# Optimization experiments

Hardware: AMD Instinct MI355X
Metric: run time of the kernel (lower is better)

Reference implementation:

```python
"""Hybrid conditioned decoder block: parallel RetNet retention + RWKV-7 time mixing, merged by per-channel sigmoid gates, followed by a SwiGLU FFN.

Inputs:  x (BATCH, SEQ, D_MODEL) float32 residual stream
         c (BATCH, D_MODEL) float32 per-sequence conditioning vector
         positions (BATCH, SEQ) int32 monotone token positions (used by the retention rotary)
         plus per-layer parameters stacked on a leading DEPTH axis.
Output:  (BATCH, SEQ, D_MODEL) float32.
"""
import jax, jax.numpy as jnp
from jax import lax

D_MODEL = 2048
BATCH = 2
SEQ = 4096
DEPTH = 1

RET_HEADS = 4
RET_QK_DIM = 256
RET_V_DIM = 256
RET_WIDTH = RET_HEADS * RET_QK_DIM
RET_CHUNK = 128
ROPE_BASE = 10000.0
RWKV_HEAD = 64
RWKV_WIDTH = 1024
RWKV_HEADS = RWKV_WIDTH // RWKV_HEAD
DECAY_LORA = 96
ICLR_LORA = 96
GATE_LORA = 256
FFN_HIDDEN = ((8 * D_MODEL // 3 + 255) // 256) * 256
N_BRANCH = 2
RET_COLS = 4 * RET_WIDTH
SHIFT_COLS = 3 * RWKV_WIDTH + DECAY_LORA + ICLR_LORA + GATE_LORA
GATE_COLS = N_BRANCH * D_MODEL
IN_COLS = RET_COLS + SHIFT_COLS + GATE_COLS
NORM_EPS = 1e-6
GN_EPS_RET = 1e-5
GN_EPS_RWKV = 64e-5


F32 = jnp.float32


def rms_norm(x, gain):
    xf = x.astype(F32)
    y = xf * lax.rsqrt(jnp.mean(xf * xf, axis=-1, keepdims=True) + NORM_EPS)
    return (y * gain.astype(F32)).astype(x.dtype)


def head_group_norm(y, eps):
    mu = jnp.mean(y, axis=-1, keepdims=True)
    var = jnp.mean(jnp.square(y - mu), axis=-1, keepdims=True)
    return (y - mu) * lax.rsqrt(var + eps)


def rotary(t, pos):
    half = t.shape[-1] // 2
    inv_freq = ROPE_BASE ** (-jnp.arange(half, dtype=F32) / half)
    ang = pos.astype(F32)[..., None] * inv_freq
    cos = jnp.cos(ang)[:, :, None, :]
    sin = jnp.sin(ang)[:, :, None, :]
    t1, t2 = t[..., :half], t[..., half:]
    return jnp.concatenate([t1 * cos - t2 * sin, t1 * sin + t2 * cos], axis=-1)


def retention_chunkwise(q, k, v, pos):
    """Causal multi-scale retention, chunkwise-recurrent form.
    q, k (B, S, H, dk), v (B, S, H, dv) float32 -> (B, S, H, dv)."""
    b, s, h, dk = q.shape
    dv = v.shape[-1]
    n = s // RET_CHUNK
    q = rotary(q, pos)
    k = rotary(k, pos) * (dk ** -0.5)

    def to_chunks(t):
        return t.reshape(b, n, RET_CHUNK, h, t.shape[-1]).transpose(0, 3, 1, 2, 4)

    qc, kc, vc = to_chunks(q), to_chunks(k), to_chunks(v)
    log_gamma = jnp.log(1.0 - 2.0 ** (-5.0 - jnp.arange(h, dtype=F32)))
    idx = jnp.arange(RET_CHUNK, dtype=F32)
    dist = idx[:, None] - idx[None, :]
    decay_intra = jnp.where(dist >= 0,
                            jnp.exp(log_gamma[:, None, None] * jnp.maximum(dist, 0.0)),
                            0.0)
    scores = jnp.einsum('bhncd,bhnsd->bhncs', qc, kc) * decay_intra[None, :, None]
    intra = jnp.einsum('bhncs,bhnsv->bhncv', scores, vc)

    zeta = jnp.exp(log_gamma[:, None] * (RET_CHUNK - 1.0 - idx))
    kv = jnp.einsum('bhncd,hc,bhncv->bhndv', kc, zeta, vc)
    chunk_decay = jnp.exp(log_gamma * RET_CHUNK)[None, :, None, None]

    def step(state, kv_n):
        return state * chunk_decay + kv_n, state

    _, states_before = lax.scan(step, jnp.zeros((b, h, dk, dv), F32), jnp.moveaxis(kv, 2, 0))
    states_before = jnp.moveaxis(states_before, 0, 2)
    xi = jnp.exp(log_gamma[:, None] * (idx + 1.0))
    cross = jnp.einsum('bhncd,bhndv->bhncv', qc, states_before) * xi[None, :, None, :, None]
    out = intra + cross
    return out.transpose(0, 2, 3, 1, 4).reshape(b, s, h, dv)


def rwkv7_recurrence(r, w, k, v, a_vec, b_vec):
    """S_t = S_{t-1} (diag(w_t) + a_t^T b_t) + v_t^T k_t ;  y_t = S_t r_t.
    All inputs (B, S, H, N) float32; state (B, H, N_v, N_k)."""
    b, s, h, n = r.shape

    def step(state, inp):
        r_t, w_t, k_t, v_t, a_t, b_t = inp
        sa = jnp.einsum('bhvk,bhk->bhv', state, a_t)
        state = (state * w_t[:, :, None, :] + sa[..., None] * b_t[:, :, None, :]
                 + v_t[..., None] * k_t[:, :, None, :])
        return state, jnp.einsum('bhvk,bhk->bhv', state, r_t)

    xs = tuple(jnp.moveaxis(t, 1, 0) for t in (r, w, k, v, a_vec, b_vec))
    _, ys = lax.scan(step, jnp.zeros((b, h, n, n), F32), xs)
    return jnp.moveaxis(ys, 0, 1)


def hybrid_mixer(u, pos, w_in, b_gate, mu_shift, w0, w_decay_up, a0, w_iclr_up, w_gate_up,
                 k_k, k_a, r_k, lnx_w, lnx_b, w_ret_out, w_rwkv_out, w_o):
    bsz, s, _ = u.shape
    z = u @ w_in
    z_ret = z[..., :RET_COLS]
    z_rw = z[..., RET_COLS:RET_COLS + SHIFT_COLS]
    z_gate = z[..., RET_COLS + SHIFT_COLS:]

    q, k, v, g_ret = jnp.split(z_ret.astype(F32), 4, axis=-1)
    q = q.reshape(bsz, s, RET_HEADS, RET_QK_DIM)
    k = k.reshape(bsz, s, RET_HEADS, RET_QK_DIM)
    v = v.reshape(bsz, s, RET_HEADS, RET_V_DIM)
    y_ret = head_group_norm(retention_chunkwise(q, k, v, pos), GN_EPS_RET)
    y_ret = (jax.nn.silu(g_ret) * y_ret.reshape(bsz, s, RET_WIDTH)).astype(u.dtype)

    z_rw = z_rw.astype(F32)
    z_prev = jnp.pad(z_rw[:, :-1], ((0, 0), (1, 0), (0, 0)))
    z_rw = z_rw + (z_prev - z_rw) * mu_shift.astype(F32)
    o1, o2, o3 = RWKV_WIDTH, 2 * RWKV_WIDTH, 3 * RWKV_WIDTH
    o4, o5 = o3 + DECAY_LORA, o3 + DECAY_LORA + ICLR_LORA
    r, kw, vw = z_rw[..., :o1], z_rw[..., o1:o2], z_rw[..., o2:o3]
    zw, za, zg = z_rw[..., o3:o4], z_rw[..., o4:o5], z_rw[..., o5:]
    w_log = -jax.nn.softplus(-(w0.astype(F32) + jnp.tanh(zw) @ w_decay_up.astype(F32))) - 0.5
    decay = jnp.exp(-jnp.exp(w_log))
    iclr = jax.nn.sigmoid(a0.astype(F32) + za @ w_iclr_up.astype(F32))
    g_rw = jax.nn.sigmoid(zg) @ w_gate_up.astype(F32)

    heads = lambda t: t.reshape(bsz, s, RWKV_HEADS, RWKV_HEAD)
    r, kw, vw, decay, iclr = heads(r), heads(kw), heads(vw), heads(decay), heads(iclr)
    kk = kw * k_k.astype(F32).reshape(RWKV_HEADS, RWKV_HEAD)
    kk = kk / jnp.maximum(jnp.linalg.norm(kk, axis=-1, keepdims=True), 1e-12)
    k_mod = kw * (1.0 + (iclr - 1.0) * k_a.astype(F32).reshape(RWKV_HEADS, RWKV_HEAD))
    y_rw = rwkv7_recurrence(r, decay, k_mod, vw, -kk, kk * iclr)
    y_rw = (head_group_norm(y_rw, GN_EPS_RWKV) * lnx_w.astype(F32).reshape(RWKV_HEADS, RWKV_HEAD)
            + lnx_b.astype(F32).reshape(RWKV_HEADS, RWKV_HEAD))
    y_rw = y_rw + jnp.sum(r * k_mod * r_k.astype(F32), axis=-1, keepdims=True) * vw
    y_rw = (y_rw.reshape(bsz, s, RWKV_WIDTH) * g_rw).astype(u.dtype)

    gates = jax.nn.sigmoid(z_gate + b_gate)
    gate_ret, gate_rw = jnp.split(gates, N_BRANCH, axis=-1)
    merged = gate_ret * (y_ret @ w_ret_out) + gate_rw * (y_rw @ w_rwkv_out)
    return merged @ w_o


def swiglu(u, w_ffn_in, w_ffn_out):
    gate, up = jnp.split(u @ w_ffn_in, 2, axis=-1)
    return (jax.nn.silu(gate) * up) @ w_ffn_out


def setup_inputs(seed: int = 0) -> dict:
    key = jax.random.key(seed)
    ks = jax.random.split(key, 32)
    nrm = lambda k, shape, scale: jax.random.normal(k, shape, F32) * scale
    L, D = DEPTH, D_MODEL
    strides = jax.random.randint(ks[2], (BATCH, SEQ), 1, 3, dtype=jnp.int32)
    offset = jax.random.randint(ks[3], (BATCH, 1), 0, 1024, dtype=jnp.int32)
    positions = (offset + jnp.cumsum(strides, axis=1) - 1).astype(jnp.int32)
    w0 = (jnp.broadcast_to(jnp.linspace(-6.0, -1.0, RWKV_WIDTH, dtype=F32), (L, RWKV_WIDTH))
          + nrm(ks[9], (L, RWKV_WIDTH), 0.1))
    return {
        "x": nrm(ks[0], (BATCH, SEQ, D), 1.0),
        "c": nrm(ks[1], (BATCH, D), 1.0),
        "positions": positions,
        "w_ada": nrm(ks[4], (L, D, 6 * D), 0.5 * D ** -0.5),
        "b_ada": nrm(ks[5], (L, 6 * D), 0.01),
        "norm_mix": 1.0 + nrm(ks[6], (L, D), 0.02),
        "norm_ffn": 1.0 + nrm(ks[7], (L, D), 0.02),
        "norm_final": 1.0 + nrm(ks[8], (D,), 0.02),
        "w_in": nrm(ks[10], (L, D, IN_COLS), D ** -0.5),
        "b_gate": nrm(ks[11], (L, GATE_COLS), 0.1),
        "mu_shift": jax.random.uniform(ks[12], (L, SHIFT_COLS), F32),
        "w0": w0,
        "w_decay_up": nrm(ks[13], (L, DECAY_LORA, RWKV_WIDTH), 0.1),
        "a0": nrm(ks[14], (L, RWKV_WIDTH), 0.1),
        "w_iclr_up": nrm(ks[15], (L, ICLR_LORA, RWKV_WIDTH), 0.5 * ICLR_LORA ** -0.5),
        "w_gate_up": nrm(ks[16], (L, GATE_LORA, RWKV_WIDTH), GATE_LORA ** -0.5),
        "k_k": 0.85 + nrm(ks[17], (L, RWKV_WIDTH), 0.02),
        "k_a": 1.0 + nrm(ks[18], (L, RWKV_WIDTH), 0.02),
        "r_k": nrm(ks[19], (L, RWKV_HEADS, RWKV_HEAD), 0.1),
        "lnx_w": 1.0 + nrm(ks[20], (L, RWKV_WIDTH), 0.02),
        "lnx_b": nrm(ks[21], (L, RWKV_WIDTH), 0.01),
        "w_ret_out": nrm(ks[22], (L, RET_WIDTH, D), RET_WIDTH ** -0.5),
        "w_rwkv_out": nrm(ks[23], (L, RWKV_WIDTH, D), RWKV_WIDTH ** -0.5),
        "w_o": nrm(ks[24], (L, D, D), D ** -0.5),
        "w_ffn_in": nrm(ks[25], (L, D, 2 * FFN_HIDDEN), D ** -0.5),
        "w_ffn_out": nrm(ks[26], (L, FFN_HIDDEN, D), FFN_HIDDEN ** -0.5),
    }


def reference(x, c, positions, w_ada, b_ada, norm_mix, norm_ffn, norm_final, w_in, b_gate,
              mu_shift, w0, w_decay_up, a0, w_iclr_up, w_gate_up, k_k, k_a, r_k, lnx_w, lnx_b,
              w_ret_out, w_rwkv_out, w_o, w_ffn_in, w_ffn_out):
    h = x
    c_act = jax.nn.silu(c)
    for l in range(DEPTH):
        mod = c_act @ w_ada[l] + b_ada[l]
        sh1, sc1, g1, sh2, sc2, g2 = [m[:, None, :] for m in jnp.split(mod, 6, axis=-1)]
        u = rms_norm(h, norm_mix[l]) * (1.0 + sc1) + sh1
        h = h + g1 * hybrid_mixer(u, positions, w_in[l], b_gate[l], mu_shift[l], w0[l],
                                  w_decay_up[l], a0[l], w_iclr_up[l], w_gate_up[l], k_k[l],
                                  k_a[l], r_k[l], lnx_w[l], lnx_b[l], w_ret_out[l],
                                  w_rwkv_out[l], w_o[l])
        u = rms_norm(h, norm_ffn[l]) * (1.0 + sc2) + sh2
        h = h + g2 * swiglu(u, w_ffn_in[l], w_ffn_out[l])
    return rms_norm(h, norm_final)
```

## Files before the change

kernel.hip:

```cpp
#include <hip/hip_runtime.h>
#include <cstdio>
#include <cstdint>

#define GAS __attribute__((address_space(1)))
#define LAS __attribute__((address_space(3)))
typedef unsigned short bf16_t;
typedef short bf16x8 __attribute__((ext_vector_type(8)));
typedef short s16x4 __attribute__((ext_vector_type(4)));
typedef float f32x4 __attribute__((ext_vector_type(4)));
typedef float f32x2 __attribute__((ext_vector_type(2)));
typedef unsigned u32x4 __attribute__((ext_vector_type(4)));
typedef unsigned u32x2 __attribute__((ext_vector_type(2)));
typedef __bf16 bf16x2_t __attribute__((ext_vector_type(2)));

constexpr int BATCH = 2, SEQ = 4096, M = BATCH * SEQ, D = 2048;
constexpr int ZC = 11776;
constexpr int ZO_Q = 0, ZO_K = 1024, ZO_V = 2048, ZO_G = 3072, ZO_RW = 4096, ZO_R = 4096, ZO_KW = 5120, ZO_VW = 6144, ZO_ZW = 7168, ZO_ZA = 7264, ZO_ZG = 7360, ZO_GATE = 7680;
constexpr int IN_COLS = 11712, FFH = 5632, FF2 = 2 * FFH;
constexpr int NWAVES = 8, NTHR = 512;
constexpr float NORM_EPS = 1e-6f;

constexpr size_t MiB = 1u << 20;
constexpr size_t WS_CTL = 0, CTL_ZERO_BYTES = 256 * 1024;
constexpr size_t WS_WIN = 1 * MiB;
constexpr size_t WS_U = 47 * MiB;
constexpr size_t WS_WMRG = 79 * MiB;
constexpr size_t WS_WO = 87 * MiB;
constexpr size_t WS_WF1 = 95 * MiB;
constexpr size_t WS_WF2 = 139 * MiB;
constexpr size_t WS_LORA = 161 * MiB;
constexpr size_t WS_ROPE = 162 * MiB;
constexpr size_t WS_Y = 170 * MiB;
constexpr size_t WS_Z = 202 * MiB;
constexpr size_t WS_END = 386 * MiB;
constexpr size_t WS_SF = WS_WIN;
constexpr int CW_TMO = 0, CW_CODE = 1, CW_ADA = 64, CW_Q0 = 128, CW_Q1 = 192, CW_Q2 = 256, CW_Q3 = 320, CW_BAR = 4096, CW_CNT = 8192, CW_MOD = 16384, CW_RSS1 = 49152, CW_RSS2 = 57344;

constexpr int RING_BYTES = 143360;
constexpr int LDSCTL_OFF = RING_BYTES, MISC_OFF = LDSCTL_OFF + 320;
constexpr int LDS_BYTES = 147456;

#define RLX_AGENT __ATOMIC_RELAXED, __HIP_MEMORY_SCOPE_AGENT
#define LDS_WAIT() asm volatile("s_waitcnt lgkmcnt(0)" ::: "memory")
#define VM_WAIT() asm volatile("s_waitcnt vmcnt(0)" ::: "memory")
__device__ __forceinline__ unsigned cvtpk(float lo, float hi) { f32x2 v = {lo, hi}; bf16x2_t b = __builtin_convertvector(v, bf16x2_t); return __builtin_bit_cast(unsigned, b); }
__device__ __forceinline__ float bflo(unsigned u) { return __uint_as_float(u << 16); }
__device__ __forceinline__ float bfhi(unsigned u) { return __uint_as_float(u & 0xffff0000u); }
__device__ __forceinline__ float bf2f(bf16_t b) { return __uint_as_float((unsigned)b << 16); }
__device__ __forceinline__ float sigmoidf_(float x) { return __builtin_amdgcn_rcpf(1.0f + __expf(-x)); }
__device__ __forceinline__ float siluf_(float x) { return x * __builtin_amdgcn_rcpf(1.0f + __expf(-x)); }
template <int CTRL> __device__ __forceinline__ float dppf(float v) { return __uint_as_float((unsigned)__builtin_amdgcn_update_dpp(0, (int)__float_as_uint(v), CTRL, 0xf, 0xf, true)); }
__device__ __forceinline__ float row_sum16(float v) {
    v += dppf<0xB1>(v); v += dppf<0x4E>(v); v += dppf<0x141>(v); v += dppf<0x140>(v); return v;
}
__device__ __forceinline__ float wave_sum(float v) {
    v = row_sum16(v);
    const unsigned u = __float_as_uint(v);
    return (__uint_as_float(__builtin_amdgcn_readlane(u, 0)) + __uint_as_float(__builtin_amdgcn_readlane(u, 16))) + (__uint_as_float(__builtin_amdgcn_readlane(u, 32)) + __uint_as_float(__builtin_amdgcn_readlane(u, 48)));
}
__device__ __forceinline__ s16x4 trread(const LAS unsigned char* p) {
    typedef short v4i16_t __attribute__((ext_vector_type(4)));
    return __builtin_bit_cast(s16x4, __builtin_amdgcn_ds_read_tr16_b64_v4i16((LAS v4i16_t*)p));
}
#define PK8(lo, hi) (bf16x8){lo[0], lo[1], lo[2], lo[3], hi[0], hi[1], hi[2], hi[3]}

#define XB_TMO      128
#define XB_XCNT(j)  (256  + 64 * (j))
#define XB_XSUB(j)  (1280 + 64 * (j))
#define XB_XGEN(j)  (2304 + 64 * (j))
#define XB_TOP      3328
#define XB_TOPGEN   3392
#define XCD_BAR_WORDS 3456
#define XB_SPIN_CAP (1u << 20)
__device__ __forceinline__ unsigned xb_ld(unsigned* p)              { return __hip_atomic_load(p, __ATOMIC_RELAXED, __HIP_MEMORY_SCOPE_AGENT); }
__device__ __forceinline__ unsigned xb_add(unsigned* p, unsigned v) { return __hip_atomic_fetch_add(p, v, __ATOMIC_RELAXED, __HIP_MEMORY_SCOPE_AGENT); }
__device__ __forceinline__ unsigned xb_xcc_id() { return (unsigned)__builtin_amdgcn_s_getreg((3 << 11) | 20) & 0xFu; }
#define XB_SPIN(cond, bar) do { unsigned _sp = 0; while (cond) { __builtin_amdgcn_s_sleep(1); \
    if ((++_sp & 255u) == 0u) { if (xb_ld(&(bar)[XB_TMO])) break; if (_sp > XB_SPIN_CAP) { atomicAdd(&(bar)[XB_TMO], 1u); break; } } } } while (0)
struct XcdBarrier { unsigned* bar; unsigned x; volatile LAS unsigned* st; };
__device__ __forceinline__ XcdBarrier xcd_barrier_post(unsigned* bar, volatile LAS unsigned* st) {
    XcdBarrier b; b.bar = bar; b.x = xb_xcc_id(); b.st = st;
    if (threadIdx.x == 0) (void)xb_add(&bar[XB_XCNT(b.x)], 1u);
    return b;
}
__device__ __forceinline__ void xcd_barrier_complete(unsigned* bar, unsigned x, unsigned& nloc, unsigned& nx) {
    const unsigned G = gridDim.x * gridDim.y * gridDim.z;
    unsigned sum, cnt, mine, sp = 0u;
    for (;;) {
        sum = 0u; cnt = 0u; mine = 0u;
#pragma unroll
        for (unsigned j = 0; j < 16; ++j) { const unsigned c = xb_ld(&bar[XB_XCNT(j)]); sum += c; cnt += (c > 0u) ? 1u : 0u; mine = (j == x) ? c : mine; }
        if (sum == G) break;
        __builtin_amdgcn_s_sleep(1);
        if ((++sp & 255u) == 0u) { if (xb_ld(&bar[XB_TMO])) break; if (sp > XB_SPIN_CAP) { atomicAdd(&bar[XB_TMO], 1u); break; } }
    }
    nloc = mine > 0u ? mine : 1u; nx = cnt > 0u ? cnt : 1u;
}
__device__ __forceinline__ void xcd_barrier(const XcdBarrier& b) {
    asm volatile("s_waitcnt vmcnt(0)" ::: "memory");
    __syncthreads();
    if (threadIdx.x == 0) {
        unsigned* bar = b.bar;
        __builtin_amdgcn_s_waitcnt(0);
        unsigned nloc = b.st[0], nx = b.st[1];
        if (nloc == 0u) { xcd_barrier_complete(bar, b.x, nloc, nx); b.st[0] = nloc; b.st[1] = nx; }
        const unsigned old = xb_add(&bar[XB_XSUB(b.x)], 1u);
        const unsigned gen = old / nloc;
        if (old + 1u == (gen + 1u) * nloc) {
            __builtin_amdgcn_fence(__ATOMIC_RELEASE, "agent");
            asm volatile("s_waitcnt vmcnt(0)" ::: "memory");
            const unsigned og = xb_add(&bar[XB_TOP], 1u);
            const unsigned tg = og / nx;
            if (og + 1u == (tg + 1u) * nx) xb_add(&bar[XB_TOPGEN], 1u);
            else XB_SPIN(xb_ld(&bar[XB_TOPGEN]) == tg, bar);
            __builtin_amdgcn_fence(__ATOMIC_ACQUIRE, "agent");
            xb_add(&bar[XB_XGEN(b.x)], 1u);
            asm volatile("s_waitcnt vmcnt(0)" ::: "memory");
        } else {
            XB_SPIN(xb_ld(&bar[XB_XGEN(b.x)]) == gen, bar);
            __builtin_amdgcn_fence(__ATOMIC_ACQUIRE, "agent");
            asm volatile("s_waitcnt vmcnt(0)" ::: "memory");
        }
    }
    __syncthreads();
}

namespace pg8 {
constexpr int BM = 256, BK = 64, HALF = 128, HTB = HALF * BK * 2, STAGE_BYTES = 8 * HTB, NXCD = 8, WGM = 8;
__host__ __device__ __forceinline__ int lds_byte(int r, int c) { const int st = (r >> 4) * 2 + (c >> 5), rr = r & 15, cc = c & 31, ob = rr * 64 + cc * 2; return st * 1024 + (ob ^ (((ob >> 9) & 1) << 5)); }
__host__ __device__ __forceinline__ void stage_rc(int b, int& R, int& C) { const int st = b / 1024, sb = b % 1024, swz = sb ^ (((sb >> 9) & 1) << 5); R = (st >> 1) * 16 + swz / 64; C = (st & 1) * 32 + (swz % 64) / 2; }
__host__ __device__ __forceinline__ int perm32(int rho) { const int n = rho >> 4, i = rho & 15; return 8 * (i >> 2) + 4 * n + (i & 3); }
struct Unit { int pm, pn; };
struct Gemm { const bf16_t* A; const bf16_t* Bt; int M, N, K, lda, ldb, tmid; };
struct StaticOrder {
    int nM, nN, nwg, G, c;
    __device__ void init(int M_, int N_, int G_, int c_) { nM = M_ / BM; nN = N_ / BM; nwg = nM * nN; G = G_; c = c_; }
    __device__ bool next(int i, Unit& u) const {
        const long L = (long)i * G + c; if (L >= nwg) return false;
        int wgid = (int)L; { const int q = nwg / NXCD, r = nwg % NXCD, xcd = wgid % NXCD, off = wgid / NXCD; wgid = (xcd < r ? xcd * (q + 1) : r * (q + 1) + (xcd - r) * q) + off; }
        const int nig = WGM * nN, gid = wgid / nig, fm = gid * WGM, gsz = (nM - fm) < WGM ? (nM - fm) : WGM;
        u.pm = fm + ((wgid % nig) % gsz); u.pn = (wgid % nig) / gsz; return true;
    }
};
template <class Epi, bool ALIGN_EPI, bool SP2>
__device__ __forceinline__ void gemm_phase(LAS unsigned char* lds, const Gemm g, const StaticOrder& S, const Epi& E) {
    const int tid = threadIdx.x, wid = __builtin_amdgcn_readfirstlane(tid >> 6), lane = tid & 63, wr = wid >> 2, wc = wid & 3, fr = lane & 15, fq = lane >> 4;
    const int K = g.K, nt = K / BK;
    unsigned voffA[2], voffB[2];
#pragma unroll
    for (int i = 0; i < 2; ++i) { int R, C; stage_rc(tid * 16 + i * 8192, R, C); const int Rb = Epi::PERM ? ((R & ~31) + perm32(R & 31)) : R;
        voffA[i] = (unsigned)(R * g.lda + C) * 2u; voffB[i] = (unsigned)(Rb * g.ldb + C) * 2u; }
    const size_t kstep = (size_t)(BK * 2);
    const size_t hstepA = (size_t)HALF * g.lda * 2, hstepB = (size_t)HALF * g.ldb * 2;
    const size_t tstepA = 2 * hstepA, tstepB = 2 * hstepB;
    const unsigned ldsw = (unsigned)wid * 1024u;
    const int aoff = lds_byte(wr * 64 + fr, fq * 8), boff = lds_byte(wc * 32 + fr, fq * 8);
#define PG8_SA(b, h) (((b) * 2 + (h)) * HTB)
#define PG8_SB(b, h) ((4 + (b) * 2 + (h)) * HTB)
#define PG8_STAGE(bufoff, gbase, voff) do { _Pragma("unroll") for (int _i = 0; _i < 2; ++_i) \
        __builtin_amdgcn_global_load_lds((const unsigned*)((const char*)(gbase) + (voff)[_i]), (LAS unsigned*)(lds + (bufoff) + ldsw + _i * 8192), 16, 0, 0); } while (0)
#define PG8_LDA(dst, b, h) do { _Pragma("unroll") for (int m = 0; m < 4; ++m) _Pragma("unroll") for (int k = 0; k < 2; ++k) dst[m][k] = *(const LAS bf16x8*)(lds + PG8_SA(b, h) + aoff + m * 2048 + k * 1024); } while (0)
#define PG8_LDB(dst, b, h) do { _Pragma("unroll") for (int n = 0; n < 2; ++n) _Pragma("unroll") for (int k = 0; k < 2; ++k) dst[n][k] = *(const LAS bf16x8*)(lds + PG8_SB(b, h) + boff + n * 2048 + k * 1024); } while (0)
#define PG8_MMA(ai, bj, At, Bt) do { __builtin_amdgcn_s_setprio(1); _Pragma("unroll") for (int m = 0; m < 4; ++m) _Pragma("unroll") for (int n = 0; n < 2; ++n) _Pragma("unroll") for (int k = 0; k < 2; ++k) \
        acc[ai][bj][m][n] = __builtin_amdgcn_mfma_f32_16x16x32_bf16(Bt[n][k], At[m][k], acc[ai][bj][m][n], 0, 0, 0); __builtin_amdgcn_s_setprio(0); } while (0)
#define PG8_WAIT_V(n) asm volatile("s_waitcnt vmcnt(" #n ")" ::: "memory")
#define PG8_WAIT_L(n) asm volatile("s_waitcnt lgkmcnt(" #n ")" ::: "memory")
#define PG8_BAR __builtin_amdgcn_s_barrier()
#define PG8_SCHED __builtin_amdgcn_sched_barrier(0)
    Unit cur, nxt; int ui = 0;
    if (!S.next(0, cur)) return;
    f32x4 acc[2][2][4][2];
#pragma unroll
    for (int a = 0; a < 2; ++a)
#pragma unroll
        for (int b = 0; b < 2; ++b)
#pragma unroll
            for (int m = 0; m < 4; ++m)
#pragma unroll
                for (int n = 0; n < 2; ++n) acc[a][b][m][n] = (f32x4){0.f, 0.f, 0.f, 0.f};
    bf16x8 At[4][2], B0[2][2], B1[2][2];
    const char* cA = (const char*)g.A + (size_t)cur.pm * tstepA; const char* cB = (const char*)g.Bt + (size_t)cur.pn * tstepB;
    if constexpr (SP2) {
        PG8_STAGE(PG8_SB(0, 0), cB, voffB); PG8_STAGE(PG8_SB(0, 1), cB + hstepB, voffB); PG8_STAGE(PG8_SA(0, 0), cA, voffA); PG8_STAGE(PG8_SA(0, 1), cA + hstepA, voffA);
        if (wr == 1) PG8_BAR;
        PG8_WAIT_V(2); PG8_BAR;
        PG8_STAGE(PG8_SB(1, 0), cB + kstep, voffB); PG8_STAGE(PG8_SA(1, 0), cA + kstep, voffA); PG8_STAGE(PG8_SB(1, 1), cB + hstepB + kstep, voffB);
        PG8_WAIT_V(6); PG8_BAR;
    } else {
        PG8_STAGE(PG8_SB(0, 0), cB, voffB); PG8_STAGE(PG8_SA(0, 0), cA, voffA); PG8_STAGE(PG8_SB(0, 1), cB + hstepB, voffB); PG8_STAGE(PG8_SA(0, 1), cA + hstepA, voffA);
        if (wr == 1) PG8_BAR;
        PG8_WAIT_V(4); PG8_BAR;
        PG8_STAGE(PG8_SB(1, 0), cB + kstep, voffB); PG8_STAGE(PG8_SA(1, 0), cA + kstep, voffA); PG8_STAGE(PG8_SB(1, 1), cB + hstepB + kstep, voffB);
        PG8_WAIT_V(6); PG8_BAR;
    }
    for (;;) {
        const bool has_next = S.next(ui + 1, nxt);
        const char* nA = has_next ? (const char*)g.A + (size_t)nxt.pm * tstepA : cA; const char* nB = has_next ? (const char*)g.Bt + (size_t)nxt.pn * tstepB : cB;
        for (int t = 0; t < nt; t += 2) {
            if constexpr (Epi::HAS_MID) { if (t == g.tmid) E.mid(acc, cur, wr, wc, fr, fq); }
            const bool last = (t == nt - 2);
            const char* a1 = cA + (size_t)(t + 1) * kstep;
            const char* a2 = last ? nA : cA + (size_t)(t + 2) * kstep; const char* b2 = last ? nB : cB + (size_t)(t + 2) * kstep;
            const char* a3 = a2 + kstep; const char* b3 = b2 + kstep;
            if constexpr (SP2) {
            PG8_LDB(B0, 0, 0); PG8_LDB(B1, 0, 1); PG8_SCHED; PG8_LDA(At, 0, 0); PG8_STAGE(PG8_SA(1, 1), a1 + hstepA, voffA);
            PG8_WAIT_V(8); PG8_WAIT_L(0); PG8_BAR; PG8_MMA(0, 0, At, B0); PG8_MMA(0, 1, At, B1); PG8_BAR; PG8_SCHED;
            PG8_LDA(At, 0, 1); PG8_STAGE(PG8_SB(0, 0), b2, voffB); PG8_STAGE(PG8_SB(0, 1), b2 + hstepB, voffB); PG8_STAGE(PG8_SA(0, 0), a2, voffA);
            PG8_WAIT_V(8); PG8_WAIT_L(0); PG8_BAR; PG8_MMA(1, 0, At, B0); PG8_MMA(1, 1, At, B1); PG8_BAR; PG8_SCHED;
            PG8_LDB(B0, 1, 0); PG8_LDB(B1, 1, 1); PG8_SCHED; PG8_LDA(At, 1, 0); PG8_STAGE(PG8_SA(0, 1), a2 + hstepA, voffA);
            PG8_WAIT_V(8); PG8_WAIT_L(0); PG8_BAR; PG8_MMA(0, 0, At, B0); PG8_MMA(0, 1, At, B1); PG8_BAR; PG8_SCHED;
            PG8_LDA(At, 1, 1); PG8_STAGE(PG8_SB(1, 0), b3, voffB); PG8_STAGE(PG8_SB(1, 1), b3 + hstepB, voffB); PG8_STAGE(PG8_SA(1, 0), a3, voffA);
            PG8_WAIT_V(8); PG8_WAIT_L(0); PG8_BAR; PG8_MMA(1, 0, At, B0); PG8_MMA(1, 1, At, B1); PG8_BAR; PG8_SCHED;
            } else {
            PG8_LDB(B0, 0, 0); PG8_SCHED; PG8_LDA(At, 0, 0); PG8_STAGE(PG8_SA(1, 1), a1 + hstepA, voffA);
            PG8_WAIT_L(8); PG8_BAR; PG8_WAIT_L(0); PG8_MMA(0, 0, At, B0); PG8_BAR; PG8_SCHED;
            PG8_LDB(B1, 0, 1); PG8_STAGE(PG8_SB(0, 0), b2, voffB);
            PG8_BAR; PG8_WAIT_L(0); PG8_MMA(0, 1, At, B1); PG8_BAR;
            PG8_LDA(At, 0, 1); PG8_STAGE(PG8_SA(0, 0), a2, voffA);
            PG8_BAR; PG8_WAIT_L(0); PG8_MMA(1, 0, At, B0); PG8_BAR; PG8_SCHED;
            PG8_STAGE(PG8_SB(0, 1), b2 + hstepB, voffB);
            PG8_WAIT_V(6); PG8_BAR; PG8_MMA(1, 1, At, B1); PG8_BAR;
            PG8_LDB(B0, 1, 0); PG8_SCHED; PG8_LDA(At, 1, 0); PG8_STAGE(PG8_SA(0, 1), a2 + hstepA, voffA);
            PG8_WAIT_L(8); PG8_BAR; PG8_WAIT_L(0); PG8_MMA(0, 0, At, B0); PG8_BAR; PG8_SCHED;
            PG8_LDB(B1, 1, 1); PG8_STAGE(PG8_SB(1, 0), b3, voffB);
            PG8_BAR; PG8_WAIT_L(0); PG8_MMA(0, 1, At, B1); PG8_BAR;
            PG8_LDA(At, 1, 1); PG8_STAGE(PG8_SA(1, 0), a3, voffA);
            PG8_BAR; PG8_WAIT_L(0); PG8_MMA(1, 0, At, B0); PG8_BAR; PG8_SCHED;
            PG8_STAGE(PG8_SB(1, 1), b3 + hstepB, voffB);
            PG8_WAIT_V(6); PG8_BAR; PG8_MMA(1, 1, At, B1); PG8_BAR;
            }
        }
        if constexpr (ALIGN_EPI) { if (wr == 0) PG8_BAR; }
        if constexpr (!Epi::AFTER_DRAIN) E(acc, cur, wr, wc, fr, fq);
        if (!has_next) break;
#pragma unroll
        for (int a = 0; a < 2; ++a)
#pragma unroll
            for (int b = 0; b < 2; ++b)
#pragma unroll
                for (int m = 0; m < 4; ++m)
#pragma unroll
                    for (int n = 0; n < 2; ++n) acc[a][b][m][n] = (f32x4){0.f, 0.f, 0.f, 0.f};
        cur = nxt; cA = nA; cB = nB; ++ui;
        if constexpr (ALIGN_EPI) { if (wr == 1) PG8_BAR; }
    }
    PG8_WAIT_V(0);
    if constexpr (!ALIGN_EPI) { if (wr == 0) PG8_BAR; }
    PG8_BAR;
    if constexpr (Epi::AFTER_DRAIN) E.fused(acc, cur, wr, wc, fr, fq, wid, lane, lds);
#undef PG8_SA
#undef PG8_SB
#undef PG8_STAGE
#undef PG8_LDA
#undef PG8_LDB
#undef PG8_MMA
#undef PG8_WAIT_V
#undef PG8_WAIT_L
#undef PG8_BAR
#undef PG8_SCHED
}

struct EpiZ {
    static constexpr bool PERM = true; static constexpr bool HAS_MID = false, AFTER_DRAIN = false;
    bf16_t* Z; const float* rc; const float* rs; const float* bg;
    __device__ __forceinline__ void operator()(f32x4 (&acc)[2][2][4][2], const Unit& u, int wr, int wc, int fr, int fq) const {
        const int row0 = u.pm * BM + wr * 64 + fr, col0 = u.pn * BM + wc * 32 + 8 * fq;
        const bool rot = u.pn < 8; const float sc = (u.pn >= 4 && u.pn < 8) ? 0.0625f : 1.0f;
        const bool isg = u.pn >= ZO_GATE / 256;
        f32x4 bg00, bg01, bg10, bg11;
        if (isg) { const float* bp = bg + (col0 - ZO_GATE); bg00 = *(const f32x4*)bp; bg01 = *(const f32x4*)(bp + 4); bg10 = *(const f32x4*)(bp + HALF); bg11 = *(const f32x4*)(bp + HALF + 4); }
#pragma unroll
        for (int ai = 0; ai < 2; ++ai)
#pragma unroll
            for (int m = 0; m < 4; ++m) {
                const int row = row0 + ai * HALF + m * 16;
                f32x4 v00 = acc[ai][0][m][0], v01 = acc[ai][0][m][1], v10 = acc[ai][1][m][0], v11 = acc[ai][1][m][1];
                if (rot) {
                    const float* pc = rc + (size_t)row * 128 + wc * 32 + 8 * fq; const float* ps = rs + (size_t)row * 128 + wc * 32 + 8 * fq;
                    const f32x4 c0 = *(const f32x4*)pc, c1 = *(const f32x4*)(pc + 4), s0 = *(const f32x4*)ps, s1 = *(const f32x4*)(ps + 4);
                    const f32x4 a0 = v00 * c0 - v10 * s0, b0 = v00 * s0 + v10 * c0, a1 = v01 * c1 - v11 * s1, b1 = v01 * s1 + v11 * c1;
                    v00 = a0 * sc; v10 = b0 * sc; v01 = a1 * sc; v11 = b1 * sc;
                }
                if (isg) {
#pragma unroll
                    for (int i = 0; i < 4; ++i) { v00[i] = sigmoidf_(v00[i] + bg00[i]); v01[i] = sigmoidf_(v01[i] + bg01[i]); v10[i] = sigmoidf_(v10[i] + bg10[i]); v11[i] = sigmoidf_(v11[i] + bg11[i]); }
                }
                bf16_t* rowp = Z + (size_t)row * ZC + col0;
                u32x4 w0, w1; w0.x = cvtpk(v00[0], v00[1]); w0.y = cvtpk(v00[2], v00[3]); w0.z = cvtpk(v01[0], v01[1]); w0.w = cvtpk(v01[2], v01[3]);
                w1.x = cvtpk(v10[0], v10[1]); w1.y = cvtpk(v10[2], v10[3]); w1.z = cvtpk(v11[0], v11[1]); w1.w = cvtpk(v11[2], v11[3]);
                __builtin_nontemporal_store(w0, (u32x4*)rowp); __builtin_nontemporal_store(w1, (u32x4*)(rowp + HALF));
            }
    }
};
#define LD4F(basep, boff) (*(const f32x4*)((const char*)(basep) + (unsigned)(boff)))
#define LD2U(basep, boff) (*(const u32x2*)((const char*)(basep) + (unsigned)(boff)))
struct EpiMerge {
    static constexpr bool PERM = true, HAS_MID = true, AFTER_DRAIN = false;
    const bf16_t* Z; bf16_t* O;
    __device__ __forceinline__ void mid(f32x4 (&acc)[2][2][4][2], const Unit& u, int wr, int wc, int fr, int fq) const {
        const int row0 = u.pm * BM + wr * 64 + fr, col0 = u.pn * BM + wc * 32 + 8 * fq;
        unsigned zo = ((unsigned)row0 * ZC + ZO_GATE + col0) * 2u; asm volatile("" : "+v"(zo));
#pragma unroll
        for (int ai = 0; ai < 2; ++ai) {
#pragma unroll
            for (int m = 0; m < 4; ++m)
#pragma unroll
                for (int bj = 0; bj < 2; ++bj) {
                    const unsigned zoff = zo + (unsigned)((ai * HALF + m * 16) * ZC + bj * HALF) * 2u;
                    const u32x4 za = *(const u32x4*)((const char*)Z + zoff), zb = *(const u32x4*)((const char*)Z + zoff + 4096u);
                    f32x4 r0, r1;
                    r0[0] = bflo(za.x) * __builtin_amdgcn_rcpf(bflo(zb.x)); r0[1] = bfhi(za.x) * __builtin_amdgcn_rcpf(bfhi(zb.x)); r0[2] = bflo(za.y) * __builtin_amdgcn_rcpf(bflo(zb.y)); r0[3] = bfhi(za.y) * __builtin_amdgcn_rcpf(bfhi(zb.y));
                    r1[0] = bflo(za.z) * __builtin_amdgcn_rcpf(bflo(zb.z)); r1[1] = bfhi(za.z) * __builtin_amdgcn_rcpf(bfhi(zb.z)); r1[2] = bflo(za.w) * __builtin_amdgcn_rcpf(bflo(zb.w)); r1[3] = bfhi(za.w) * __builtin_amdgcn_rcpf(bfhi(zb.w));
                    acc[ai][bj][m][0] *= r0; acc[ai][bj][m][1] *= r1;
                }
            asm volatile("" ::: "memory");
        }
    }
    __device__ __forceinline__ void operator()(f32x4 (&acc)[2][2][4][2], const Unit& u, int wr, int wc, int fr, int fq) const {
        const int row0 = u.pm * BM + wr * 64 + fr, col0 = u.pn * BM + wc * 32 + 8 * fq;
        unsigned zo = ((unsigned)row0 * ZC + ZO_GATE + 2048 + col0) * 2u, oo = ((unsigned)row0 * 2048 + col0) * 2u; asm volatile("" : "+v"(zo), "+v"(oo));
#pragma unroll
        for (int ai = 0; ai < 2; ++ai) {
#pragma unroll
            for (int m = 0; m < 4; ++m)
#pragma unroll
                for (int bj = 0; bj < 2; ++bj) {
                    const int rb = ai * HALF + m * 16;
                    const u32x4 zb = *(const u32x4*)((const char*)Z + (zo + (unsigned)(rb * ZC + bj * HALF) * 2u));
                    const f32x4 a0 = acc[ai][bj][m][0], a1 = acc[ai][bj][m][1];
                    u32x4 w; w.x = cvtpk(a0[0] * bflo(zb.x), a0[1] * bfhi(zb.x)); w.y = cvtpk(a0[2] * bflo(zb.y), a0[3] * bfhi(zb.y)); w.z = cvtpk(a1[0] * bflo(zb.z), a1[1] * bfhi(zb.z)); w.w = cvtpk(a1[2] * bflo(zb.w), a1[3] * bfhi(zb.w));
                    *(u32x4*)((char*)O + (oo + (unsigned)(rb * 2048 + bj * HALF) * 2u)) = w;
                }
            asm volatile("" ::: "memory");
        }
    }
};
template <int MODE> struct EpiResNorm {
    static constexpr bool PERM = false, HAS_MID = false, AFTER_DRAIN = true;
    const float* base; float* hout; const float* gate; const float* gain; const float* scsh; bf16_t* uout; float* rss; unsigned* cnt;
    __device__ __forceinline__ void fused(f32x4 (&acc)[2][2][4][2], const Unit& u, int wr, int wc, int fr, int fq, int wid, int lane, LAS unsigned char* lds) const {
        const int row0 = u.pm * BM + wr * 64 + fr, col0 = u.pn * BM + wc * 32 + 4 * fq;
        const int bat = (u.pm * BM) / SEQ;
        const float* gb = gate + (size_t)bat * 12288;
        const unsigned o0 = ((unsigned)row0 * 2048 + col0) * 4u;
        f32x4 g4[2][2];
#pragma unroll
        for (int bj = 0; bj < 2; ++bj)
#pragma unroll
            for (int n = 0; n < 2; ++n) g4[bj][n] = LD4F(gb, (col0 + bj * HALF + n * 16) * 4);
#pragma unroll
        for (int ai = 0; ai < 2; ++ai)
#pragma unroll
            for (int m = 0; m < 4; ++m) {
#pragma unroll
                for (int bj = 0; bj < 2; ++bj)
#pragma unroll
                    for (int n = 0; n < 2; ++n) {
                        const unsigned off = o0 + (unsigned)((ai * HALF + m * 16) * 2048 + bj * HALF + n * 16) * 4u;
                        const f32x4 v = LD4F(base, off) + g4[bj][n] * acc[ai][bj][m][n];
                        acc[ai][bj][m][n] = v;
                        if (MODE == 0) *(f32x4*)((char*)hout + off) = v;
                    }
                asm volatile("" : "+v"(acc[ai][0][m][0]), "+v"(acc[ai][0][m][1]), "+v"(acc[ai][1][m][0]), "+v"(acc[ai][1][m][1]));
                if (m == 3) asm volatile("" ::: "memory");
            }
        LAS float* P = (LAS float*)lds;
        LAS float* S = (LAS float*)(lds + 4096);
#pragma unroll
        for (int ai = 0; ai < 2; ++ai)
#pragma unroll
            for (int m = 0; m < 4; ++m) {
                float ss = 0.f;
#pragma unroll
                for (int bj = 0; bj < 2; ++bj)
#pragma unroll
                    for (int n = 0; n < 2; ++n) { const f32x4 v = acc[ai][bj][m][n]; ss += (v[0] * v[0] + v[1] * v[1]) + (v[2] * v[2] + v[3] * v[3]); }
                ss += __shfl_xor(ss, 16); ss += __shfl_xor(ss, 32);
                if (fq == 0) P[(ai * HALF + wr * 64 + m * 16 + fr) * 4 + wc] = ss;
            }
        asm volatile("s_waitcnt lgkmcnt(0)" ::: "memory"); __syncthreads();
        const int tid = threadIdx.x;
        float* slot = rss + (size_t)u.pm * BM + tid;
        if (tid < 256) {
            const f32x4 p4 = *(const LAS f32x4*)(P + tid * 4);
            __hip_atomic_store(slot + (size_t)u.pn * 8192, (p4[0] + p4[1]) + (p4[2] + p4[3]), __ATOMIC_RELAXED, __HIP_MEMORY_SCOPE_AGENT);
        }
        asm volatile("s_waitcnt vmcnt(0)" ::: "memory");
        __syncthreads();
        unsigned* c = cnt + 64 * u.pm;
        if (tid == 0) {
            __hip_atomic_fetch_add(c, 1u, __ATOMIC_RELAXED, __HIP_MEMORY_SCOPE_AGENT);
            unsigned sp = 0;
            while (__hip_atomic_load(c, __ATOMIC_RELAXED, __HIP_MEMORY_SCOPE_AGENT) < 8u) { __builtin_amdgcn_s_sleep(2); if (++sp > (1u << 22)) break; }
            __builtin_amdgcn_fence(__ATOMIC_ACQUIRE, "agent");
            asm volatile("s_waitcnt vmcnt(0)" ::: "memory");
        }
        __syncthreads();
        if (tid < 256) {
            float tot = 0.f;
#pragma unroll
            for (int t = 0; t < 8; ++t) tot += __hip_atomic_load(slot + (size_t)t * 8192, __ATOMIC_RELAXED, __HIP_MEMORY_SCOPE_AGENT);
            S[tid] = rsqrtf(tot * (1.0f / 2048.0f) + NORM_EPS);
        }
        asm volatile("s_waitcnt lgkmcnt(0)" ::: "memory"); __syncthreads();
        const float* mb = scsh + (size_t)bat * 12288;
        unsigned u0 = ((unsigned)row0 * 2048 + col0) * 2u, o1 = o0; asm volatile("" : "+v"(u0), "+v"(o1));
#pragma unroll
        for (int ai = 0; ai < 2; ++ai)
#pragma unroll
            for (int m = 0; m < 4; ++m) {
                const int rb = ai * HALF + m * 16;
                const float rstd = S[rb + wr * 64 + fr];
#pragma unroll
                for (int bj = 0; bj < 2; ++bj)
#pragma unroll
                    for (int n = 0; n < 2; ++n) {
                        const int cb = bj * HALF + n * 16;
                        const f32x4 gn = LD4F(gain, (col0 + cb) * 4);
                        f32x4 o = acc[ai][bj][m][n] * rstd * gn;
                        if (MODE == 0) {
                            const f32x4 sc = LD4F(mb, (2048 + col0 + cb) * 4), sh = LD4F(mb, (col0 + cb) * 4);
                            o = o * (sc + 1.0f) + sh;
                            u32x2 w; w.x = cvtpk(o[0], o[1]); w.y = cvtpk(o[2], o[3]);
                            *(u32x2*)((char*)uout + (u0 + (unsigned)(rb * 2048 + cb) * 2u)) = w;
                        } else *(f32x4*)((char*)hout + (o1 + (unsigned)(rb * 2048 + cb) * 4u)) = o;
                    }
                asm volatile("" ::: "memory");
            }
    }
};
struct EpiNull {
    static constexpr bool PERM = false, HAS_MID = false, AFTER_DRAIN = false;
    __device__ __forceinline__ void operator()(f32x4 (&acc)[2][2][4][2], const Unit& u, int wr, int wc, int fr, int fq) const {
#pragma unroll
        for (int ai = 0; ai < 2; ++ai)
#pragma unroll
            for (int m = 0; m < 4; ++m) asm volatile("" :: "v"(acc[ai][0][m][0]), "v"(acc[ai][0][m][1]), "v"(acc[ai][1][m][0]), "v"(acc[ai][1][m][1]));
    }
};
template <int LDC, int COFF> struct EpiPlain {
    static constexpr bool PERM = true, HAS_MID = false, AFTER_DRAIN = false;
    bf16_t* O;
    __device__ __forceinline__ void operator()(f32x4 (&acc)[2][2][4][2], const Unit& u, int wr, int wc, int fr, int fq) const {
        const int row0 = u.pm * BM + wr * 64 + fr, col0 = COFF + u.pn * BM + wc * 32 + 8 * fq;
        const unsigned o0 = ((unsigned)row0 * LDC + col0) * 2u;
#pragma unroll
        for (int ai = 0; ai < 2; ++ai)
#pragma unroll
            for (int m = 0; m < 4; ++m)
#pragma unroll
                for (int bj = 0; bj < 2; ++bj) {
                    const f32x4 v0 = acc[ai][bj][m][0], v1 = acc[ai][bj][m][1];
                    u32x4 w; w.x = cvtpk(v0[0], v0[1]); w.y = cvtpk(v0[2], v0[3]); w.z = cvtpk(v1[0], v1[1]); w.w = cvtpk(v1[2], v1[3]);
                    *(u32x4*)((char*)O + (o0 + (unsigned)((ai * HALF + m * 16) * LDC + bj * HALF) * 2u)) = w;
                }
    }
};
struct EpiSwiglu {
    static constexpr bool PERM = true; static constexpr bool HAS_MID = false, AFTER_DRAIN = false;
    bf16_t* H;
    __device__ __forceinline__ void operator()(f32x4 (&acc)[2][2][4][2], const Unit& u, int wr, int wc, int fr, int fq) const {
        const int row0 = u.pm * BM + wr * 64 + fr, col0 = u.pn * HALF + wc * 32 + 8 * fq;
#pragma unroll
        for (int ai = 0; ai < 2; ++ai)
#pragma unroll
            for (int m = 0; m < 4; ++m) {
                const f32x4 g0 = acc[ai][0][m][0], g1 = acc[ai][0][m][1], u0 = acc[ai][1][m][0], u1 = acc[ai][1][m][1];
                f32x4 h0, h1;
#pragma unroll
                for (int i = 0; i < 4; ++i) { h0[i] = siluf_(g0[i]) * u0[i]; h1[i] = siluf_(g1[i]) * u1[i]; }
                u32x4 w; w.x = cvtpk(h0[0], h0[1]); w.y = cvtpk(h0[2], h0[3]); w.z = cvtpk(h1[0], h1[1]); w.w = cvtpk(h1[2], h1[3]);
                __builtin_nontemporal_store(w, (u32x4*)(H + (size_t)(row0 + ai * HALF + m * 16) * FFH + col0));
            }
    }
};
}

struct Frame {
    LAS unsigned char* lds; volatile LAS unsigned* MISC; unsigned* ctl;
    int tid, lane, wave, vcu, G;
    const float* const* in; float* out; unsigned char* ws;
};
#define IN_F(k) ((const float*)F.in[k])

__device__ __forceinline__ void p0_ada(Frame& F, float wscale) {
    const float* c = IN_F(1); const float* w = IN_F(3); const float* bA = IN_F(4);
    float* mod = (float*)(F.ctl + CW_MOD);
    for (int item = F.vcu; item < 48 * 4; item += F.G) {
        const int cg = item % 48, ksg = item / 48, ks = ksg * 8 + F.wave, col = cg * 256 + F.lane * 4;
        const float s0 = siluf_(c[ks * 64 + F.lane]), s1 = siluf_(c[2048 + ks * 64 + F.lane]);
        f32x4 a0 = {0.f, 0.f, 0.f, 0.f}, a1 = {0.f, 0.f, 0.f, 0.f};
        const float* wp = w + (size_t)(ks * 64) * 12288 + col;
#pragma unroll 16
        for (int kk = 0; kk < 64; ++kk) {
            const f32x4 wv = __builtin_nontemporal_load((const f32x4*)(wp + (size_t)kk * 12288));
            const float c0 = __uint_as_float(__builtin_amdgcn_readlane(__float_as_uint(s0), kk)), c1 = __uint_as_float(__builtin_amdgcn_readlane(__float_as_uint(s1), kk));
            a0 += wv * c0; a1 += wv * c1;
        }
        LAS float* red = (LAS float*)F.lds;
#pragma unroll
        for (int i = 0; i < 4; ++i) { red[(F.wave * 8 + i) * 64 + F.lane] = a0[i]; red[(F.wave * 8 + 4 + i) * 64 + F.lane] = a1[i]; }
        __syncthreads();
        {
            float sum = 0.f;
#pragma unroll
            for (int ww = 0; ww < 8; ++ww) sum += red[(ww * 8 + F.wave) * 64 + F.lane];
            const int i = F.wave & 3, bt = F.wave >> 2, cc = cg * 256 + F.lane * 4 + i;
            if (ksg == 0) sum += bA[cc];
            atomicAdd(mod + bt * 12288 + cc, sum * wscale);
        }
        asm volatile("s_waitcnt vmcnt(0)" ::: "memory");
        __syncthreads();
        if (F.tid == 0) __hip_atomic_fetch_add(F.ctl + CW_ADA, 1u, __ATOMIC_RELAXED, __HIP_MEMORY_SCOPE_AGENT);
    }
}
__device__ __forceinline__ void p0_wait_ada(Frame& F, unsigned want) {
    unsigned sp = 0;
    while (__hip_atomic_load(F.ctl + CW_ADA, __ATOMIC_RELAXED, __HIP_MEMORY_SCOPE_AGENT) < want) { __builtin_amdgcn_s_sleep(4); if (++sp > (1u << 22)) break; }
    __builtin_amdgcn_fence(__ATOMIC_ACQUIRE, "agent");
    asm volatile("s_waitcnt vmcnt(0)" ::: "memory");
}
constexpr int TI0 = 32 * 183, TI1 = 16 * 32, TI2 = 16 * 32, TI3 = 32 * 32, TI4 = 32 * 176, TI5 = 88 * 32;
constexpr int TR_WIN_LO = 0, TR_WIN_HI = TI0, TR_MO_LO = TI0, TR_MO_HI = TI0 + TI1 + TI2 + TI3, TR_F1_LO = TR_MO_HI, TR_F1_HI = TR_MO_HI + TI4, TR_F2_LO = TR_F1_HI, TR_F2_HI = TR_F1_HI + TI5;
struct TrItem { const float* src; int Ns, k0, n0; bf16_t* dst; int dpitch, drow, dk0; };
__device__ __forceinline__ TrItem tr_decode(Frame& F, int it) {
    TrItem t; int r = it;
    if (r < TI0) { const int kb = r / 183, nb = r % 183, n0 = nb * 64; t = TrItem{IN_F(8), IN_COLS, kb * 64, n0, (bf16_t*)(F.ws + WS_WIN), 2048, n0 < 7616 ? n0 : n0 + 64, kb * 64}; return t; } r -= TI0;
    if (r < TI1) { const int kb = r / 32, nb = r % 32; t = TrItem{IN_F(21), 2048, kb * 64, nb * 64, (bf16_t*)(F.ws + WS_WMRG), 2048, nb * 64, kb * 64}; return t; } r -= TI1;
    if (r < TI2) { const int kb = r / 32, nb = r % 32; t = TrItem{IN_F(22), 2048, kb * 64, nb * 64, (bf16_t*)(F.ws + WS_WMRG), 2048, nb * 64, 1024 + kb * 64}; return t; } r -= TI2;
    if (r < TI3) { const int kb = r / 32, nb = r % 32; t = TrItem{IN_F(23), 2048, kb * 64, nb * 64, (bf16_t*)(F.ws + WS_WO), 2048, nb * 64, kb * 64}; return t; } r -= TI3;
    if (r < TI4) { const int kb = r / 176, nb = r % 176, n0 = nb * 64, half = n0 / FFH, jj = n0 % FFH;
        t = TrItem{IN_F(24), FF2, kb * 64, n0, (bf16_t*)(F.ws + WS_WF1), 2048, (jj / 128) * 256 + half * 128 + (jj % 128), kb * 64}; return t; } r -= TI4;
    { const int kb = r / 32, nb = r % 32; t = TrItem{IN_F(25), 2048, kb * 64, nb * 64, (bf16_t*)(F.ws + WS_WF2), FFH, nb * 64, kb * 64}; return t; }
}
__device__ __forceinline__ void tr_load(const TrItem& t, f32x4 (&v)[16], int lane) {
#pragma unroll
    for (int i = 0; i < 16; ++i) v[i] = __builtin_nontemporal_load((const f32x4*)(t.src + (size_t)(t.k0 + 4 * i + (lane >> 4)) * t.Ns + t.n0 + (lane & 15) * 4));
}
__device__ __forceinline__ void tr_finish(const TrItem& t, const f32x4 (&v)[16], LAS float* scr, int lane) {
#pragma unroll
    for (int i = 0; i < 16; ++i) { LAS float* sp = scr + (4 * i + (lane >> 4)) * 65 + (lane & 15) * 4; sp[0] = v[i][0]; sp[1] = v[i][1]; sp[2] = v[i][2]; sp[3] = v[i][3]; }
    LDS_WAIT(); asm volatile("" ::: "memory");
    const int c = lane >> 3;
#pragma unroll
    for (int j = 0; j < 8; ++j) {
        const int n = (lane & 7) + 8 * j; const LAS float* sp = scr + (8 * c) * 65 + n;
        u32x4 o; o.x = cvtpk(sp[0], sp[65]); o.y = cvtpk(sp[2 * 65], sp[3 * 65]); o.z = cvtpk(sp[4 * 65], sp[5 * 65]); o.w = cvtpk(sp[6 * 65], sp[7 * 65]);
        *(u32x4*)(t.dst + (size_t)(t.drow + n) * t.dpitch + t.dk0 + 8 * c) = o;
    }
    LDS_WAIT(); asm volatile("" ::: "memory");
}
__device__ __forceinline__ void p0_transposes(Frame& F, int lo, int n, int gw, int NGW) {
    LAS float* scr = (LAS float*)(F.lds + F.wave * 16896);
    f32x4 va[16], vb[16];
    int ia = gw;
    if (ia >= n) return;
    TrItem ta = tr_decode(F, lo + ia), tb = ta;
    tr_load(ta, va, F.lane);
    for (;;) {
        const int ib = ia + NGW;
        if (ib < n) { tb = tr_decode(F, lo + ib); tr_load(tb, vb, F.lane); }
        tr_finish(ta, va, scr, F.lane);
        if (ib >= n) break;
        ia = ib + NGW;
        if (ia < n) { ta = tr_decode(F, lo + ia); tr_load(ta, va, F.lane); }
        tr_finish(tb, vb, scr, F.lane);
        if (ia >= n) break;
    }
}
__device__ __forceinline__ void p0_small(Frame& F, int v0) {
    const int gt = (F.vcu - v0) * NTHR + F.tid, NT = (F.G - v0) * NTHR;
    bf16_t* lt = (bf16_t*)(F.ws + WS_LORA);
    for (int it = gt; it < 12288 + 12288 + 32768; it += NT) {
        const float* src; int kc, col, KK; bf16_t* dst;
        if (it < 12288) { src = IN_F(12); kc = it >> 10; col = it & 1023; KK = 96; dst = lt; }
        else if (it < 24576) { src = IN_F(14); kc = (it - 12288) >> 10; col = it & 1023; KK = 96; dst = lt + 1024 * 96; }
        else { src = IN_F(15); kc = (it - 24576) >> 10; col = it & 1023; KK = 256; dst = lt + 2 * 1024 * 96; }
        float v[8];
#pragma unroll
        for (int e = 0; e < 8; ++e) v[e] = src[(size_t)(kc * 8 + e) * 1024 + col];
        u32x4 o; o.x = cvtpk(v[0], v[1]); o.y = cvtpk(v[2], v[3]); o.z = cvtpk(v[4], v[5]); o.w = cvtpk(v[6], v[7]);
        *(u32x4*)(dst + (size_t)col * KK + kc * 8) = o;
    }
    for (int it = gt; it < 16384; it += NT) ((u32x4*)((bf16_t*)(F.ws + WS_WIN) + (size_t)7616 * 2048))[it] = (u32x4){0u, 0u, 0u, 0u};
    const int* pos = (const int*)F.in[2];
    float* rc = (float*)(F.ws + WS_ROPE); float* rs = rc + (size_t)M * 128;
    for (int idx = gt; idx < M * 128; idx += NT) {
        const int tok = idx >> 7, j = idx & 127;
        const double y = -(double)j * (9.210340371976184 / 128.0);
        const double nn = __builtin_rint(y * 1.4426950408889634), r = __builtin_fma(-nn, 6.93147180369123816490e-01, y) - nn * 1.90821492927058770002e-10;
        double e = 1.0 / 87178291200.0;
        e = e * r + 1.0 / 6227020800.0; e = e * r + 1.0 / 479001600.0; e = e * r + 1.0 / 39916800.0; e = e * r + 1.0 / 3628800.0; e = e * r + 1.0 / 362880.0; e = e * r + 1.0 / 40320.0;
        e = e * r + 1.0 / 5040.0; e = e * r + 1.0 / 720.0; e = e * r + 1.0 / 120.0; e = e * r + 1.0 / 24.0; e = e * r + 1.0 / 6.0; e = e * r + 0.5; e = e * r + 1.0; e = e * r + 1.0;
        const long long sh = (long long)nn; const double sc = __builtin_bit_cast(double, (unsigned long long)(1023 + sh) << 52);
        const float inv = (float)(e * sc);
        const float ang = (float)pos[tok] * inv;
        const double a = (double)ang;
        const double qn = __builtin_rint(a * 6.36619772367581382433e-01);
        double t = __builtin_fma(-qn, 1.57079632673412561417e+00, a); t = __builtin_fma(-qn, 6.07710050650619224932e-11, t);
        const double z = t * t;
        const double sn = t + t * z * (-1.66666666666666324348e-01 + z * (8.33333333332248946124e-03 + z * (-1.98412698298579493134e-04 + z * (2.75573137070700676789e-06 + z * (-2.50507602534068634195e-08 + z * 1.58969099521155010221e-10)))));
        const double cs = 1.0 - 0.5 * z + z * z * (4.16666666666666019037e-02 + z * (-1.38888888888741095749e-03 + z * (2.48015872894767294178e-05 + z * (-2.75573143513906633035e-07 + z * (2.08757232129817482790e-09 + z * -1.13596475577881948265e-11)))));
        const int qd = (int)((long long)qn & 3);
        const double so = (qd == 0) ? sn : (qd == 1) ? cs : (qd == 2) ? -sn : -cs;
        const double co = (qd == 0) ? cs : (qd == 1) ? -sn : (qd == 2) ? -cs : sn;
        rc[idx] = (float)co; rs[idx] = (float)so;
    }
}
__device__ __forceinline__ void norm_mod_rows(Frame& F, const float* src, const float* gain, int sc_off, int sh_off, bf16_t* dst) {
    const float* mod = (const float*)(F.ctl + CW_MOD);
    const int gw = F.vcu * NWAVES + F.wave, NGW = F.G * NWAVES;
    f32x4 v[8], nx[8], cg[8], ch[8];
    if (gw < M) {
#pragma unroll
        for (int j = 0; j < 8; ++j) nx[j] = __builtin_nontemporal_load((const f32x4*)(src + (size_t)gw * D) + F.lane + 64 * j);
    }
    int cur_b = -1;
    for (int row = gw; row < M; row += NGW) {
        float ss = 0.f;
#pragma unroll
        for (int j = 0; j < 8; ++j) { v[j] = nx[j]; ss += (v[j][0] * v[j][0] + v[j][1] * v[j][1]) + (v[j][2] * v[j][2] + v[j][3] * v[j][3]); }
        if (row + NGW < M) {
#pragma unroll
            for (int j = 0; j < 8; ++j) nx[j] = __builtin_nontemporal_load((const f32x4*)(src + (size_t)(row + NGW) * D) + F.lane + 64 * j);
        }
        const int bt = row / SEQ;
        if (bt != cur_b) {
            cur_b = bt; const float* mb = mod + (size_t)bt * 12288;
#pragma unroll
            for (int j = 0; j < 8; ++j) { const int col = 256 * j + 4 * F.lane; cg[j] = *(const f32x4*)(gain + col) * (*(const f32x4*)(mb + sc_off + col) + 1.0f); ch[j] = *(const f32x4*)(mb + sh_off + col); }
        }
        const float rstd = rsqrtf(wave_sum(ss) * (1.0f / D) + NORM_EPS);
#pragma unroll
        for (int j = 0; j < 8; ++j) {
            const f32x4 o = v[j] * rstd * cg[j] + ch[j];
            u32x2 w; w.x = cvtpk(o[0], o[1]); w.y = cvtpk(o[2], o[3]);
            *(u32x2*)(dst + (size_t)row * D + 256 * j + 4 * F.lane) = w;
        }
    }
}
__device__ __forceinline__ void final_norm_rows(Frame& F, float* io, const float* gain) {
    const int gw = F.vcu * NWAVES + F.wave, NGW = F.G * NWAVES;
    for (int row = gw; row < M; row += NGW) {
        f32x4* xr = (f32x4*)(io + (size_t)row * D) + F.lane;
        f32x4 v[8]; float ss = 0.f;
#pragma unroll
        for (int j = 0; j < 8; ++j) { v[j] = xr[64 * j]; ss += (v[j][0] * v[j][0] + v[j][1] * v[j][1]) + (v[j][2] * v[j][2] + v[j][3] * v[j][3]); }
        const float rstd = rsqrtf(wave_sum(ss) * (1.0f / D) + NORM_EPS);
#pragma unroll
        for (int j = 0; j < 8; ++j) { const f32x4 gn = *(const f32x4*)(gain + 256 * j + 4 * F.lane); xr[64 * j] = v[j] * rstd * gn; }
    }
}

constexpr int RK_PITCH = 528, RV_PITCH = 544;
__device__ __forceinline__ float ret_lg2(int h) { return log2f(1.0f - exp2f(-5.0f - (float)h)); }
__device__ __forceinline__ u32x4 scale8(u32x4 v, float s) {
    u32x4 o; o.x = cvtpk(bflo(v.x) * s, bfhi(v.x) * s); o.y = cvtpk(bflo(v.y) * s, bfhi(v.y) * s); o.z = cvtpk(bflo(v.z) * s, bfhi(v.z) * s); o.w = cvtpk(bflo(v.w) * s, bfhi(v.w) * s); return o;
}
__device__ __forceinline__ void ret_kv_unit(Frame& F, int unit) {
    const int n = unit & 31, bh = unit >> 5, h = bh & 3, b = bh >> 2;
    const bf16_t* Z = (const bf16_t*)(F.ws + WS_Z);
    const size_t row0 = (size_t)b * SEQ + (size_t)n * 128;
    const float lg2 = ret_lg2(h);
    LAS unsigned char* Kt = F.lds; LAS unsigned char* Vt = F.lds + 64 * RV_PITCH;
    const int w = F.wave, lane = F.lane, li = lane & 15, g = lane >> 4, q = li >> 2, p = li & 3;
    f32x4 acc[2][16];
#pragma unroll
    for (int a = 0; a < 2; ++a)
#pragma unroll
        for (int d = 0; d < 16; ++d) acc[a][d] = (f32x4){0.f, 0.f, 0.f, 0.f};
    for (int hh = 0; hh < 2; ++hh) {
#pragma unroll
        for (int i = 0; i < 4; ++i) {
            const int e = F.tid + NTHR * i, row = e >> 5, ch = e & 31;
            const bf16_t* zr = Z + (row0 + 64 * hh + row) * ZC + 256 * h + 8 * ch;
            const u32x4 kv = *(const u32x4*)(zr + ZO_K), vv = *(const u32x4*)(zr + ZO_V);
            const float zeta = exp2f((float)(127 - (64 * hh + row)) * lg2);
            *(LAS u32x4*)(Kt + row * RV_PITCH + ch * 16) = scale8(kv, zeta);
            *(LAS u32x4*)(Vt + row * RV_PITCH + ch * 16) = vv;
        }
        __syncthreads();
#pragma unroll
        for (int ks = 0; ks < 2; ++ks) {
            const LAS unsigned char* ka = Kt + (32 * ks + 8 * g + q) * RV_PITCH + (32 * w + 4 * p) * 2;
            const s16x4 a0l = trread(ka), a0h = trread(ka + 4 * RV_PITCH), a1l = trread(ka + 32), a1h = trread(ka + 32 + 4 * RV_PITCH);
            const bf16x8 a0 = PK8(a0l, a0h), a1 = PK8(a1l, a1h);
            const LAS unsigned char* vb = Vt + (32 * ks + 8 * g + q) * RV_PITCH + (4 * p) * 2;
#pragma unroll
            for (int d = 0; d < 16; ++d) {
                const s16x4 bl = trread(vb + d * 32), bhh = trread(vb + d * 32 + 4 * RV_PITCH);
                const bf16x8 bb = PK8(bl, bhh);
                acc[0][d] = __builtin_amdgcn_mfma_f32_16x16x32_bf16(a0, bb, acc[0][d], 0, 0, 0);
                acc[1][d] = __builtin_amdgcn_mfma_f32_16x16x32_bf16(a1, bb, acc[1][d], 0, 0, 0);
            }
        }
        __syncthreads();
    }
    bf16_t* SF = (bf16_t*)(F.ws + WS_SF) + (size_t)unit * 65536;
#pragma unroll
    for (int d = 0; d < 16; ++d) {
        u32x4 o; o.x = cvtpk(acc[0][d][0], acc[0][d][1]); o.y = cvtpk(acc[0][d][2], acc[0][d][3]); o.z = cvtpk(acc[1][d][0], acc[1][d][1]); o.w = cvtpk(acc[1][d][2], acc[1][d][3]);
        *(u32x4*)(SF + ((size_t)(w * 16 + d) * 64 + lane) * 8) = o;
    }
}
__device__ __forceinline__ void ret_scan(Frame& F, int nblk) {
    for (int gt = F.vcu * NTHR + F.tid; gt < 65536; gt += nblk * NTHR) {
    const int bh = gt >> 13, off = gt & 8191, h = bh & 3;
    const float cd = exp2f(128.0f * ret_lg2(h));
    u32x4* p = (u32x4*)(F.ws + WS_SF) + (size_t)bh * 32 * 8192 + off;
    float s[8];
#pragma unroll
    for (int e = 0; e < 8; ++e) s[e] = 0.f;
#pragma unroll 8
    for (int n = 0; n < 32; ++n) {
        const u32x4 kv = __builtin_nontemporal_load(p + (size_t)n * 8192);
        u32x4 o; o.x = cvtpk(s[0], s[1]); o.y = cvtpk(s[2], s[3]); o.z = cvtpk(s[4], s[5]); o.w = cvtpk(s[6], s[7]);
        __builtin_nontemporal_store(o, p + (size_t)n * 8192);
        s[0] = s[0] * cd + bflo(kv.x); s[1] = s[1] * cd + bfhi(kv.x); s[2] = s[2] * cd + bflo(kv.y); s[3] = s[3] * cd + bfhi(kv.y);
        s[4] = s[4] * cd + bflo(kv.z); s[5] = s[5] * cd + bfhi(kv.z); s[6] = s[6] * cd + bflo(kv.w); s[7] = s[7] * cd + bfhi(kv.w);
    }
    }
}
__device__ __forceinline__ void ret_out_unit(Frame& F, int unit) {
    const int n = unit & 31, bh = unit >> 5, h = bh & 3, b = bh >> 2;
    const bf16_t* Z = (const bf16_t*)(F.ws + WS_Z);
    const size_t row0 = (size_t)b * SEQ + (size_t)n * 128;
    const float lg2 = ret_lg2(h);
    LAS unsigned char* Kt = F.lds; LAS unsigned char* Vt = F.lds + 128 * RK_PITCH;
    const int w = F.wave, lane = F.lane, li = lane & 15, g = lane >> 4, q = li >> 2, p = li & 3;
    const int c0 = 16 * w; const size_t myrow = row0 + c0 + li;
    const bf16_t* zq = Z + myrow * ZC + ZO_Q + 256 * h;
    bf16x8 qn[8];
    f32x4 acc[16];
#pragma unroll
    for (int d = 0; d < 16; ++d) acc[d] = (f32x4){0.f, 0.f, 0.f, 0.f};
    if (n > 0) {
        const u32x4* SFv = (const u32x4*)((const bf16_t*)(F.ws + WS_SF) + (size_t)unit * 65536);
        u32x4 stg[16];
#pragma unroll
        for (int i = 0; i < 16; ++i) stg[i] = SFv[F.tid + NTHR * i];
        bf16x8 qp[8];
#pragma unroll
        for (int ks = 0; ks < 8; ++ks) {
            const s16x4 lo = *(const s16x4*)(zq + 32 * ks + 4 * g), hi = *(const s16x4*)(zq + 32 * ks + 16 + 4 * g);
            qp[ks] = PK8(lo, hi);
        }
#pragma unroll
        for (int i = 0; i < 16; ++i) *(LAS u32x4*)(F.lds + (F.tid + NTHR * i) * 16) = stg[i];
        __syncthreads();
#pragma unroll
        for (int d = 0; d < 16; ++d)
#pragma unroll
            for (int ks = 0; ks < 8; ++ks) {
                const bf16x8 a = *(const LAS bf16x8*)(F.lds + ((ks * 16 + d) * 64 + lane) * 16);
                acc[d] = __builtin_amdgcn_mfma_f32_16x16x32_bf16(a, qp[ks], acc[d], 0, 0, 0);
            }
        const float xi = exp2f((float)(c0 + li + 1) * lg2);
#pragma unroll
        for (int d = 0; d < 16; ++d) acc[d] *= xi;
        __syncthreads();
    }
#pragma unroll
    for (int i = 0; i < 8; ++i) {
        const int e = F.tid + NTHR * i, row = e >> 5, ch = e & 31;
        const bf16_t* zr = Z + (row0 + row) * ZC + 256 * h + 8 * ch;
        *(LAS u32x4*)(Kt + row * RK_PITCH + ch * 16) = *(const u32x4*)(zr + ZO_K);
        *(LAS u32x4*)(Vt + row * RV_PITCH + ch * 16) = *(const u32x4*)(zr + ZO_V);
    }
#pragma unroll
    for (int ks = 0; ks < 8; ++ks) qn[ks] = *(const bf16x8*)(zq + 32 * ks + 8 * g);
    __syncthreads();
    for (int st2 = 0; 2 * st2 <= w; ++st2) {
        f32x4 X0 = {0.f, 0.f, 0.f, 0.f}, X1 = {0.f, 0.f, 0.f, 0.f};
        const bool has1 = (2 * st2 + 1 <= w);
        const LAS unsigned char* kb = Kt + (32 * st2 + li) * RK_PITCH + (8 * g) * 2;
#pragma unroll
        for (int ks = 0; ks < 8; ++ks) X0 = __builtin_amdgcn_mfma_f32_16x16x32_bf16(*(const LAS bf16x8*)(kb + ks * 64), qn[ks], X0, 0, 0, 0);
        if (has1) {
#pragma unroll
            for (int ks = 0; ks < 8; ++ks) X1 = __builtin_amdgcn_mfma_f32_16x16x32_bf16(*(const LAS bf16x8*)(kb + 16 * RK_PITCH + ks * 64), qn[ks], X1, 0, 0, 0);
        }
        const int cl = c0 + li;
#pragma unroll
        for (int i = 0; i < 4; ++i) {
            const int d0 = cl - (32 * st2 + 4 * g + i), d1 = d0 - 16;
            X0[i] = d0 >= 0 ? X0[i] * exp2f((float)d0 * lg2) : 0.f;
            X1[i] = (has1 && d1 >= 0) ? X1[i] * exp2f((float)d1 * lg2) : 0.f;
        }
        u32x4 pbu; pbu.x = cvtpk(X0[0], X0[1]); pbu.y = cvtpk(X0[2], X0[3]); pbu.z = cvtpk(X1[0], X1[1]); pbu.w = cvtpk(X1[2], X1[3]);
        const bf16x8 pb = __builtin_bit_cast(bf16x8, pbu);
        const LAS unsigned char* vb = Vt + (32 * st2 + 4 * g + q) * RV_PITCH + (4 * p) * 2;
#pragma unroll
        for (int d = 0; d < 16; ++d) {
            const s16x4 lo = trread(vb + d * 32), hi = trread(vb + d * 32 + 16 * RV_PITCH);
            const bf16x8 a = PK8(lo, hi);
            acc[d] = __builtin_amdgcn_mfma_f32_16x16x32_bf16(a, pb, acc[d], 0, 0, 0);
        }
    }
    float s = 0.f;
#pragma unroll
    for (int d = 0; d < 16; ++d) s += (acc[d][0] + acc[d][1]) + (acc[d][2] + acc[d][3]);
    s += __shfl_xor(s, 16); s += __shfl_xor(s, 32);
    const float mean = s * (1.0f / 256.0f);
    float qv = 0.f;
#pragma unroll
    for (int d = 0; d < 16; ++d) { const f32x4 dd = acc[d] - mean; qv += (dd[0] * dd[0] + dd[1] * dd[1]) + (dd[2] * dd[2] + dd[3] * dd[3]); }
    qv += __shfl_xor(qv, 16); qv += __shfl_xor(qv, 32);
    const float rstd = rsqrtf(qv * (1.0f / 256.0f) + 1e-5f);
    bf16_t* Y = (bf16_t*)(F.ws + WS_Y);
#pragma unroll
    for (int d = 0; d < 16; ++d) {
        const int col = 256 * h + 16 * d + 4 * g;
        const u32x2 gz = *(const u32x2*)(Z + myrow * ZC + ZO_G + col);
        const f32x4 o = (acc[d] - mean) * rstd;
        u32x2 wv; wv.x = cvtpk(o[0] * siluf_(bflo(gz.x)), o[1] * siluf_(bfhi(gz.x))); wv.y = cvtpk(o[2] * siluf_(bflo(gz.y)), o[3] * siluf_(bfhi(gz.y)));
        *(u32x2*)(Y + myrow * 2048 + col) = wv;
    }
    __syncthreads();
}

template <int ACT> __device__ __forceinline__ bf16x8 shift_frag(const bf16_t* Z, size_t row, bool has_prev, int zcol, const float* mu) {
    const u32x4 cu = *(const u32x4*)(Z + row * ZC + zcol);
    u32x4 pv = {0u, 0u, 0u, 0u}; if (has_prev) pv = *(const u32x4*)(Z + (row - 1) * ZC + zcol);
    const f32x4 m0 = *(const f32x4*)(mu + (zcol - ZO_RW)), m1 = *(const f32x4*)(mu + (zcol - ZO_RW) + 4);
    float v[8]; const unsigned cw[4] = {cu.x, cu.y, cu.z, cu.w}, pw[4] = {pv.x, pv.y, pv.z, pv.w};
#pragma unroll
    for (int e = 0; e < 4; ++e) {
        const float c0 = bflo(cw[e]), c1 = bfhi(cw[e]), p0 = bflo(pw[e]), p1 = bfhi(pw[e]);
        const float mm0 = (e < 2) ? m0[2 * e] : m1[2 * e - 4], mm1 = (e < 2) ? m0[2 * e + 1] : m1[2 * e - 3];
        v[2 * e] = c0 + (p0 - c0) * mm0; v[2 * e + 1] = c1 + (p1 - c1) * mm1;
    }
#pragma unroll
    for (int e = 0; e < 8; ++e) { if (ACT == 1) v[e] = 2.0f * __builtin_amdgcn_rcpf(1.0f + __expf(-2.0f * v[e])) - 1.0f; if (ACT == 2) v[e] = sigmoidf_(v[e]); }
    u32x4 o; o.x = cvtpk(v[0], v[1]); o.y = cvtpk(v[2], v[3]); o.z = cvtpk(v[4], v[5]); o.w = cvtpk(v[6], v[7]);
    return __builtin_bit_cast(bf16x8, o);
}
__device__ __forceinline__ void shift8(const bf16_t* Z, size_t row, bool has_prev, int zcol, const float* mu, float (&v)[8]) {
    const u32x4 cu = *(const u32x4*)(Z + row * ZC + zcol);
    u32x4 pv = {0u, 0u, 0u, 0u}; if (has_prev) pv = *(const u32x4*)(Z + (row - 1) * ZC + zcol);
    const f32x4 m0 = *(const f32x4*)(mu + (zcol - ZO_RW)), m1 = *(const f32x4*)(mu + (zcol - ZO_RW) + 4);
    const unsigned cw[4] = {cu.x, cu.y, cu.z, cu.w}, pw[4] = {pv.x, pv.y, pv.z, pv.w};
#pragma unroll
    for (int e = 0; e < 4; ++e) {
        const float c0 = bflo(cw[e]), c1 = bfhi(cw[e]), p0 = bflo(pw[e]), p1 = bfhi(pw[e]);
        const float mm0 = (e < 2) ? m0[2 * e] : m1[2 * e - 4], mm1 = (e < 2) ? m0[2 * e + 1] : m1[2 * e - 3];
        v[2 * e] = c0 + (p0 - c0) * mm0; v[2 * e + 1] = c1 + (p1 - c1) * mm1;
    }
}

constexpr size_t RWC_QTF = 0, RWC_NTF = 16 * MiB, RWC_RWF = 32 * MiB, RWC_Y0F = 48 * MiB;
constexpr size_t WS_XF = WS_U;
constexpr size_t WS_P63 = WS_U + 16 * MiB;
constexpr size_t WS_BON = WS_U + 17 * MiB;
constexpr size_t WS_SG = WS_U + 18 * MiB;
constexpr int TP = 144;
constexpr int T_AT = 0, T_BT = 9216, T_KT = 18432, T_RT = 27648, T_VV = 36864, T_AAB = 46080, T_AAK = 55296, T_RB = 64512, T_RK = 73728, T_WW = 82944, T_U0 = 92160;
constexpr int F_PD = 101376, F_PI = 117760, F_SEG = 134144, F_P63 = 136192, F_DIAG = 136448, F_DT = F_DIAG + 4096;
__device__ __forceinline__ bf16x8 rowfrag(const LAS unsigned char* tile, int row, int s, int g) { return *(const LAS bf16x8*)(tile + row * TP + (32 * s + 8 * g) * 2); }
__device__ __forceinline__ bf16x8 permfrag(const LAS unsigned char* tile, int row, int s, int g) {
    const s16x4 lo = *(const LAS s16x4*)(tile + row * TP + (32 * s + 4 * g) * 2), hi = *(const LAS s16x4*)(tile + row * TP + (32 * s + 16 + 4 * g) * 2); return PK8(lo, hi);
}
__device__ __forceinline__ bf16x8 trfrag(const LAS unsigned char* tile, int s, int col0, int g, int q, int p) {
    const LAS unsigned char* a = tile + (32 * s + 8 * g + q) * TP + (col0 + 4 * p) * 2;
    const s16x4 lo = trread(a), hi = trread(a + 4 * TP); return PK8(lo, hi);
}
__device__ __forceinline__ unsigned short f2bf1(float f) { return (unsigned short)(cvtpk(f, 0.f) & 0xffffu); }
__device__ __forceinline__ bf16x8 pack8(const f32x4& a, const f32x4& b) { u32x4 o; o.x = cvtpk(a[0], a[1]); o.y = cvtpk(a[2], a[3]); o.z = cvtpk(b[0], b[1]); o.w = cvtpk(b[2], b[3]); return __builtin_bit_cast(bf16x8, o); }
__device__ __forceinline__ bf16x8 pack4z(const f32x4& a) { u32x4 o; o.x = cvtpk(a[0], a[1]); o.y = cvtpk(a[2], a[3]); o.z = 0u; o.w = 0u; return __builtin_bit_cast(bf16x8, o); }

__device__ __forceinline__ void rwkv_chunk_unit(Frame& F, int bunit) {
    const int hg = bunit & 1, n = (bunit >> 1) & 63, b = bunit >> 7;
    const bf16_t* Z = (const bf16_t*)(F.ws + WS_Z); const float* mu = IN_F(10);
    const bf16_t* lt = (const bf16_t*)(F.ws + WS_LORA);
    const size_t row0 = (size_t)b * SEQ + (size_t)n * 64;
    const int w = F.wave, lane = F.lane, li = lane & 15, g = lane >> 4, q = li >> 2, p = li & 3;
    LAS unsigned char* lds = F.lds;
    bf16x8 af[3];
    {
        const int mat = w >> 2, tt = w & 3;
        const size_t row = row0 + 16 * tt + li; const bool hp = (n * 64 + 16 * tt + li) > 0;
#pragma unroll
        for (int ks = 0; ks < 3; ++ks) af[ks] = mat == 0 ? shift_frag<1>(Z, row, hp, ZO_ZW + 32 * ks + 8 * g, mu) : shift_frag<0>(Z, row, hp, ZO_ZA + 32 * ks + 8 * g, mu);
    }
    {
        const int t = F.tid >> 3, c0 = hg * 128 + (F.tid & 7) * 16;
        const size_t row = row0 + t; const bool hp = (n * 64 + t) > 0;
        bf16_t* sg = (bf16_t*)(F.ws + WS_SG) + row * 256 + c0;
        *(bf16x8*)sg = shift_frag<2>(Z, row, hp, ZO_ZG + c0, mu);
        *(bf16x8*)(sg + 8) = shift_frag<2>(Z, row, hp, ZO_ZG + c0 + 8, mu);
    }
#define RW_S0(h_) do { const int mat_ = w >> 2, tt_ = w & 3; const bf16_t* wt_ = lt + (size_t)mat_ * 1024 * 96; LAS float* pre_ = (LAS float*)(lds + (mat_ == 0 ? F_PD : F_PI)); \
        _Pragma("unroll") for (int ct_ = 0; ct_ < 4; ++ct_) { f32x4 acc_ = {0.f, 0.f, 0.f, 0.f}; \
            _Pragma("unroll") for (int ks_ = 0; ks_ < 3; ++ks_) { const bf16x8 bfr_ = *(const bf16x8*)(wt_ + (size_t)((h_) * 64 + 16 * ct_ + li) * 96 + 32 * ks_ + 8 * g); \
                acc_ = __builtin_amdgcn_mfma_f32_16x16x32_bf16(af[ks_], bfr_, acc_, 0, 0, 0); } \
            _Pragma("unroll") for (int i_ = 0; i_ < 4; ++i_) pre_[(16 * tt_ + 4 * g + i_) * 64 + 16 * ct_ + li] = acc_[i_]; } } while (0)
#define RW_ZLOAD(h_) do { const bf16_t* zb_ = Z + (row0 + 8 * w) * ZC + (h_) * 64 + lane; const bool hp_ = (n * 64 + 8 * w) > 0; \
        zr[0] = hp_ ? *(zb_ - ZC + ZO_R) : (bf16_t)0; zk[0] = hp_ ? *(zb_ - ZC + ZO_KW) : (bf16_t)0; zv[0] = hp_ ? *(zb_ - ZC + ZO_VW) : (bf16_t)0; \
        _Pragma("unroll") for (int j_ = 0; j_ < 8; ++j_) { zr[j_ + 1] = zb_[(size_t)j_ * ZC + ZO_R]; zk[j_ + 1] = zb_[(size_t)j_ * ZC + ZO_KW]; zv[j_ + 1] = zb_[(size_t)j_ * ZC + ZO_VW]; } } while (0)
    {
        for (int e = F.tid; e < 4 * 6 * 256; e += NTHR) {
            const int mt = e >> 8, el = e & 255, m = mt / 6, k6 = mt % 6, tt = (k6 >= 5) ? 2 : (k6 >= 3) ? 1 : 0, ct = (k6 >= 5) ? 3 : (k6 >= 3) ? (k6 - 3 + 2) : (k6 + 1);
            *(LAS unsigned short*)(lds + (m == 0 ? T_AAB : m == 1 ? T_AAK : m == 2 ? T_RB : T_RK) + (16 * tt + (el >> 4)) * TP + (16 * ct + (el & 15)) * 2) = 0;
        }
    }
    bf16_t zr[9], zk[9], zv[9];
    RW_ZLOAD(hg * 8);
    RW_S0(hg * 8);
    for (int hh = 0; hh < 8; ++hh) {
    const int h = hg * 8 + hh, unit = (b * 16 + h) * 64 + n;
    __syncthreads();
    float aj[8], bj[8], kmj[8], rj[8], vj[8], lwj[8], Lj[8];
    {
        const int c = lane, hc = h * 64 + c;
        const float w0 = IN_F(11)[hc], a0 = IN_F(13)[hc], k_k = IN_F(16)[hc], k_a = IN_F(17)[hc], r_k = IN_F(18)[hc];
        const float mur = mu[hc], muk = mu[1024 + hc], muv = mu[2048 + hc];
        const LAS float* PD = (const LAS float*)(lds + F_PD); const LAS float* PI = (const LAS float*)(lds + F_PI);
        float pr = bf2f(zr[0]), pk = bf2f(zk[0]), pvv = bf2f(zv[0]);
        float bonv[8], run = 0.f;
#pragma unroll
        for (int j = 0; j < 8; ++j) {
            const float cr = bf2f(zr[j + 1]), ck = bf2f(zk[j + 1]), cv = bf2f(zv[j + 1]);
            const float r = cr + (pr - cr) * mur, kw = ck + (pk - ck) * muk, vw = cv + (pvv - cv) * muv;
            pr = cr; pk = ck; pvv = cv;
            const float y = -(w0 + PD[(8 * w + j) * 64 + c]);
            const float sp = fmaxf(y, 0.f) + __logf(1.0f + __expf(-fabsf(y)));
            const float lw = -__expf(-sp - 0.5f);
            const float icl = sigmoidf_(a0 + PI[(8 * w + j) * 64 + c]);
            const float kkr = kw * k_k;
            const float inv = __builtin_amdgcn_rsqf(fmaxf(wave_sum(kkr * kkr), 1e-24f));
            const float kk = kkr * inv, km = kw * (1.0f + (icl - 1.0f) * k_a);
            bonv[j] = wave_sum(r * km * r_k);
            aj[j] = -kk; bj[j] = kk * icl; kmj[j] = km; rj[j] = r; vj[j] = vw; lwj[j] = lw; run += lw; Lj[j] = run;
        }
        ((LAS float*)(lds + F_SEG))[w * 64 + c] = run;
        if (lane < 8) { float bsel = bonv[0];
#pragma unroll
            for (int j = 1; j < 8; ++j) bsel = (lane == j) ? bonv[j] : bsel;
            ((float*)(F.ws + WS_BON))[(size_t)unit * 64 + 8 * w + lane] = bsel; }
    }
    __syncthreads();
    {
        const int c = lane; const LAS float* SEG = (const LAS float*)(lds + F_SEG);
        float off = 0.f, tot = 0.f;
#pragma unroll
        for (int ww = 0; ww < 8; ++ww) { const float sgv = SEG[ww * 64 + c]; tot += sgv; off += (ww < w) ? sgv : 0.f; }
        if (w == 0) { const float p63 = __expf(tot); ((LAS float*)(lds + F_P63))[c] = p63; ((float*)(F.ws + WS_P63))[(size_t)unit * 64 + c] = p63; }
#pragma unroll
        for (int j = 0; j < 8; ++j) {
            const float L = off + Lj[j], e1 = __expf(L - lwj[j]), e2 = __expf(-L), e3 = __builtin_amdgcn_rcpf(e2);
            const int to = (8 * w + j) * TP + c * 2;
            *(LAS unsigned short*)(lds + T_AT + to) = f2bf1(aj[j] * e1);
            *(LAS unsigned short*)(lds + T_BT + to) = f2bf1(bj[j] * e2);
            *(LAS unsigned short*)(lds + T_KT + to) = f2bf1(kmj[j] * e2);
            *(LAS unsigned short*)(lds + T_RT + to) = f2bf1(rj[j] * e3);
            *(LAS unsigned short*)(lds + T_VV + to) = f2bf1(vj[j]);
        }
    }
    if (hh < 7) { RW_ZLOAD(h + 1); RW_S0(h + 1); }
    __syncthreads();
    if (w == 0) {
#pragma unroll
        for (int tt = 0; tt < 4; ++tt) {
            f32x4 acc = {0.f, 0.f, 0.f, 0.f};
            acc = __builtin_amdgcn_mfma_f32_16x16x32_bf16(rowfrag(lds + T_AT, 16 * tt + li, 0, g), rowfrag(lds + T_BT, 16 * tt + li, 0, g), acc, 0, 0, 0);
            acc = __builtin_amdgcn_mfma_f32_16x16x32_bf16(rowfrag(lds + T_AT, 16 * tt + li, 1, g), rowfrag(lds + T_BT, 16 * tt + li, 1, g), acc, 0, 0, 0);
#pragma unroll
            for (int e = 0; e < 4; ++e) {
                const float v = (li < 4 * g + e) ? acc[e] : 0.f;
                ((LAS float*)(lds + F_DIAG))[(tt * 16 + 4 * g + e) * 16 + li] = v;
                *(LAS unsigned short*)(lds + T_AAB + (16 * tt + 4 * g + e) * TP + (16 * tt + li) * 2) = f2bf1(v);
            }
        }
        asm volatile("s_waitcnt lgkmcnt(0)" ::: "memory");
        const int bb = lane >> 4, jc = li; const LAS float* DG = (const LAS float*)(lds + F_DIAG) + bb * 256;
        float Tr[16];
#pragma unroll
        for (int r = 0; r < 16; ++r) {
            float acc0 = (r == jc) ? 1.f : 0.f, acc1 = 0.f;
#pragma unroll
            for (int i = 0; i < r; ++i) { if (i & 1) acc1 += DG[r * 16 + i] * Tr[i]; else acc0 += DG[r * 16 + i] * Tr[i]; }
            Tr[r] = acc0 + acc1;
        }
#pragma unroll
        for (int r = 0; r < 16; ++r) *(LAS unsigned short*)(lds + F_DT + ((bb * 16 + r) * 16 + jc) * 2) = f2bf1(Tr[r]);
    } else {
        for (int job = w - 1; job < 36; job += 7) {
            int m, tt, ct;
            if (job < 6) { m = 0; tt = (job >= 3) ? 3 : (job >= 1) ? 2 : 1; ct = job - ((tt - 1) * tt) / 2; }
            else { const int idx = job - 6, r = idx % 10; m = 1 + idx / 10; tt = (r >= 6) ? 3 : (r >= 3) ? 2 : (r >= 1) ? 1 : 0; ct = r - (tt * (tt + 1)) / 2; }
            const LAS unsigned char* srcA = lds + ((m < 2) ? T_AT : T_RT); const LAS unsigned char* srcB = lds + ((m & 1) ? T_KT : T_BT);
            LAS unsigned char* dst = lds + (m == 0 ? T_AAB : m == 1 ? T_AAK : m == 2 ? T_RB : T_RK);
            f32x4 acc = {0.f, 0.f, 0.f, 0.f};
            acc = __builtin_amdgcn_mfma_f32_16x16x32_bf16(rowfrag(srcA, 16 * tt + li, 0, g), rowfrag(srcB, 16 * ct + li, 0, g), acc, 0, 0, 0);
            acc = __builtin_amdgcn_mfma_f32_16x16x32_bf16(rowfrag(srcA, 16 * tt + li, 1, g), rowfrag(srcB, 16 * ct + li, 1, g), acc, 0, 0, 0);
            if (ct == tt) {
#pragma unroll
                for (int e = 0; e < 4; ++e) { const bool keep = (m >= 2) ? (li <= 4 * g + e) : (li < 4 * g + e); acc[e] = keep ? acc[e] : 0.f; }
            }
#pragma unroll
            for (int e = 0; e < 4; ++e) *(LAS unsigned short*)(dst + (16 * tt + 4 * g + e) * TP + (16 * ct + li) * 2) = f2bf1(acc[e]);
        }
    }
    __syncthreads();
    f32x4 av[4];
#pragma unroll
    for (int i = 0; i < 4; ++i) av[i] = (f32x4){0.f, 0.f, 0.f, 0.f};
    if (w >= 4) {
        const int ct = w - 4;
        const bf16x8 v0 = trfrag(lds + T_VV, 0, 16 * ct, g, q, p), v1 = trfrag(lds + T_VV, 1, 16 * ct, g, q, p);
#pragma unroll
        for (int tt = 0; tt < 4; ++tt) {
            av[tt] = __builtin_amdgcn_mfma_f32_16x16x32_bf16(rowfrag(lds + T_AAK, 16 * tt + li, 0, g), v0, av[tt], 0, 0, 0);
            av[tt] = __builtin_amdgcn_mfma_f32_16x16x32_bf16(rowfrag(lds + T_AAK, 16 * tt + li, 1, g), v1, av[tt], 0, 0, 0);
        }
    }
    {
        const int cs = w & 3; const bool isU = w >= 4;
        f32x4 X[4];
#pragma unroll
        for (int bb = 0; bb < 4; ++bb) {
            f32x4 acc;
            if (isU) acc = av[bb];
            else {
#pragma unroll
                for (int e = 0; e < 4; ++e) acc[e] = bf2f(*(const LAS unsigned short*)(lds + T_AT + (16 * bb + 4 * g + e) * TP + (16 * cs + li) * 2));
            }
            if (bb >= 1) {
                const f32x4 zz = {0.f, 0.f, 0.f, 0.f};
                acc = __builtin_amdgcn_mfma_f32_16x16x32_bf16(permfrag(lds + T_AAB, 16 * bb + li, 0, g), pack8(X[0], bb >= 2 ? X[1] : zz), acc, 0, 0, 0);
            }
            if (bb == 3) acc = __builtin_amdgcn_mfma_f32_16x16x32_bf16(permfrag(lds + T_AAB, 16 * bb + li, 1, g), pack4z(X[2]), acc, 0, 0, 0);
            const s16x4 dlo = *(const LAS s16x4*)(lds + F_DT + ((bb * 16 + li) * 16 + 4 * g) * 2);
            const bf16x8 ad = (bf16x8){dlo[0], dlo[1], dlo[2], dlo[3], 0, 0, 0, 0};
            X[bb] = __builtin_amdgcn_mfma_f32_16x16x32_bf16(ad, pack4z(acc), (f32x4){0.f, 0.f, 0.f, 0.f}, 0, 0, 0);
        }
        LAS unsigned char* dst = lds + (isU ? T_U0 : T_WW);
#pragma unroll
        for (int bb = 0; bb < 4; ++bb)
#pragma unroll
            for (int e = 0; e < 4; ++e) *(LAS unsigned short*)(dst + (16 * bb + 4 * g + e) * TP + (16 * cs + li) * 2) = f2bf1(X[bb][e]);
    }
    __syncthreads();
    {
        const int ct = w & 3;
        unsigned char* co = (unsigned char*)F.out;
        if (w < 4) {
            {
                const bf16x8 b0 = trfrag(lds + T_BT, 0, 16 * ct, g, q, p), b1 = trfrag(lds + T_BT, 1, 16 * ct, g, q, p);
                const float pc = ((const LAS float*)(lds + F_P63))[16 * ct + li];
                f32x4 acc[4];
#pragma unroll
                for (int tt = 0; tt < 4; ++tt) {
                    acc[tt] = __builtin_amdgcn_mfma_f32_16x16x32_bf16(trfrag(lds + T_WW, 0, 16 * tt, g, q, p), b0, (f32x4){0.f, 0.f, 0.f, 0.f}, 0, 0, 0);
                    acc[tt] = __builtin_amdgcn_mfma_f32_16x16x32_bf16(trfrag(lds + T_WW, 1, 16 * tt, g, q, p), b1, acc[tt], 0, 0, 0);
                    acc[tt] *= pc;
                }
                bf16x8* o = (bf16x8*)(co + RWC_QTF + (size_t)unit * 8192) + (ct * 2) * 64 + lane;
                o[0] = pack8(acc[0], acc[1]); o[64] = pack8(acc[2], acc[3]);
            }
            {
                const bf16x8 u0 = trfrag(lds + T_U0, 0, 16 * ct, g, q, p), u1 = trfrag(lds + T_U0, 1, 16 * ct, g, q, p);
                const bf16x8 v0 = trfrag(lds + T_VV, 0, 16 * ct, g, q, p), v1 = trfrag(lds + T_VV, 1, 16 * ct, g, q, p);
                f32x4 acc[4];
#pragma unroll
                for (int tt = 0; tt < 4; ++tt) {
                    acc[tt] = __builtin_amdgcn_mfma_f32_16x16x32_bf16(trfrag(lds + T_BT, 0, 16 * tt, g, q, p), u0, (f32x4){0.f, 0.f, 0.f, 0.f}, 0, 0, 0);
                    acc[tt] = __builtin_amdgcn_mfma_f32_16x16x32_bf16(trfrag(lds + T_BT, 1, 16 * tt, g, q, p), u1, acc[tt], 0, 0, 0);
                    acc[tt] = __builtin_amdgcn_mfma_f32_16x16x32_bf16(trfrag(lds + T_KT, 0, 16 * tt, g, q, p), v0, acc[tt], 0, 0, 0);
                    acc[tt] = __builtin_amdgcn_mfma_f32_16x16x32_bf16(trfrag(lds + T_KT, 1, 16 * tt, g, q, p), v1, acc[tt], 0, 0, 0);
                    acc[tt] *= *(const LAS f32x4*)(lds + F_P63 + (16 * tt + 4 * g) * 4);
                }
                bf16x8* o = (bf16x8*)(co + RWC_NTF + (size_t)unit * 8192) + (ct * 64 + lane) * 2;
                o[0] = pack8(acc[0], acc[1]); o[1] = pack8(acc[2], acc[3]);
            }
        } else {
            const bf16x8 rb0 = rowfrag(lds + T_RB, 16 * ct + li, 0, g), rb1 = rowfrag(lds + T_RB, 16 * ct + li, 1, g);
            {
                f32x4 acc[4];
#pragma unroll
                for (int tt = 0; tt < 4; ++tt) {
                    const s16x4 r4 = *(const LAS s16x4*)(lds + T_RT + (16 * ct + li) * TP + (16 * tt + 4 * g) * 2);
#pragma unroll
                    for (int e = 0; e < 4; ++e) acc[tt][e] = bf2f((unsigned short)r4[e]);
                    acc[tt] = __builtin_amdgcn_mfma_f32_16x16x32_bf16(trfrag(lds + T_WW, 0, 16 * tt, g, q, p), rb0, acc[tt], 0, 0, 0);
                    acc[tt] = __builtin_amdgcn_mfma_f32_16x16x32_bf16(trfrag(lds + T_WW, 1, 16 * tt, g, q, p), rb1, acc[tt], 0, 0, 0);
                }
                bf16x8* o = (bf16x8*)(co + RWC_RWF + (size_t)unit * 8192) + (ct * 2) * 64 + lane;
                o[0] = pack8(acc[0], acc[1]); o[64] = pack8(acc[2], acc[3]);
            }
            {
                const bf16x8 rk0 = rowfrag(lds + T_RK, 16 * ct + li, 0, g), rk1 = rowfrag(lds + T_RK, 16 * ct + li, 1, g);
                f32x4 acc[4];
#pragma unroll
                for (int tt = 0; tt < 4; ++tt) {
                    acc[tt] = __builtin_amdgcn_mfma_f32_16x16x32_bf16(trfrag(lds + T_U0, 0, 16 * tt, g, q, p), rb0, (f32x4){0.f, 0.f, 0.f, 0.f}, 0, 0, 0);
                    acc[tt] = __builtin_amdgcn_mfma_f32_16x16x32_bf16(trfrag(lds + T_U0, 1, 16 * tt, g, q, p), rb1, acc[tt], 0, 0, 0);
                    acc[tt] = __builtin_amdgcn_mfma_f32_16x16x32_bf16(trfrag(lds + T_VV, 0, 16 * tt, g, q, p), rk0, acc[tt], 0, 0, 0);
                    acc[tt] = __builtin_amdgcn_mfma_f32_16x16x32_bf16(trfrag(lds + T_VV, 1, 16 * tt, g, q, p), rk1, acc[tt], 0, 0, 0);
                }
                bf16x8* o = (bf16x8*)(co + RWC_Y0F + (size_t)unit * 8192) + (ct * 64 + lane) * 2;
                o[0] = pack8(acc[0], acc[1]); o[1] = pack8(acc[2], acc[3]);
            }
        }
    }
    }
#undef RW_S0
#undef RW_ZLOAD
}
constexpr int SC_R = 8, SC_D = 6, SC_SLOT = 16896;
__device__ __forceinline__ void rwkv_scan_block(Frame& F, int bh) {
    const int lane = F.lane, g = lane >> 4, w = F.wave;
    LAS unsigned char* lds = F.lds;
    const unsigned char* co = (const unsigned char*)F.out;
    const size_t u0 = (size_t)bh * 64;
    if (w >= 4) {
        const int j = w - 4;
#define SC_ISSUE(m_) do { const size_t un_ = u0 + (m_); LAS unsigned char* sl_ = lds + ((m_) % SC_R) * SC_SLOT; \
            const unsigned char* q_ = co + RWC_QTF + un_ * 8192 + lane * 16; const unsigned char* n_ = co + RWC_NTF + un_ * 8192 + (j * 64 + lane) * 32; \
            __builtin_amdgcn_global_load_lds((const unsigned*)(q_ + (2 * j) * 1024), (LAS unsigned*)(sl_ + (2 * j) * 1024), 16, 0, 0); \
            __builtin_amdgcn_global_load_lds((const unsigned*)(q_ + (2 * j + 1) * 1024), (LAS unsigned*)(sl_ + (2 * j + 1) * 1024), 16, 0, 0); \
            __builtin_amdgcn_global_load_lds((const unsigned*)(n_), (LAS unsigned*)(sl_ + 8192 + (2 * j) * 1024), 16, 0, 0); \
            __builtin_amdgcn_global_load_lds((const unsigned*)(n_ + 16), (LAS unsigned*)(sl_ + 8192 + (2 * j + 1) * 1024), 16, 0, 0); \
            __builtin_amdgcn_global_load_lds((const unsigned*)(F.ws + WS_P63 + (un_ * 64 + lane) * 4), (LAS unsigned*)(sl_ + 16384), 4, 0, 0); } while (0)
#pragma unroll
        for (int m = 0; m < SC_D; ++m) SC_ISSUE(m);
        for (int n = 0; n < 64; ++n) {
            if (n + SC_D <= 64) asm volatile("s_waitcnt vmcnt(25)" ::: "memory"); else asm volatile("s_waitcnt vmcnt(0)" ::: "memory");
            __builtin_amdgcn_s_barrier();
            if (n + SC_D < 64) SC_ISSUE(n + SC_D);
        }
#undef SC_ISSUE
        asm volatile("s_waitcnt vmcnt(0)" ::: "memory");
    } else {
        const int vs = w;
        f32x4 X[4];
#pragma unroll
        for (int i = 0; i < 4; ++i) X[i] = (f32x4){0.f, 0.f, 0.f, 0.f};
        for (int n = 0; n < 64; ++n) {
            __builtin_amdgcn_s_barrier();
            asm volatile("" ::: "memory");
            const LAS unsigned char* sl = lds + (n % SC_R) * SC_SLOT;
            bf16x8 qa[4][2]; f32x4 pv[4];
#pragma unroll
            for (int kt = 0; kt < 4; ++kt) { qa[kt][0] = *(const LAS bf16x8*)(sl + (kt * 2) * 1024 + lane * 16); qa[kt][1] = *(const LAS bf16x8*)(sl + (kt * 2 + 1) * 1024 + lane * 16); pv[kt] = *(const LAS f32x4*)(sl + 16384 + (16 * kt + 4 * g) * 4); }
            const u32x4 n0 = *(const LAS u32x4*)(sl + 8192 + (vs * 2) * 1024 + lane * 16), n1 = *(const LAS u32x4*)(sl + 8192 + (vs * 2 + 1) * 1024 + lane * 16);
            const bf16x8 xb0 = pack8(X[0], X[1]), xb1 = pack8(X[2], X[3]);
            bf16x8* xo = (bf16x8*)(F.ws + WS_XF + (u0 + n) * 8192) + (vs * 2) * 64 + lane;
            xo[0] = xb0; xo[64] = xb1;
            const unsigned nw[8] = {n0.x, n0.y, n0.z, n0.w, n1.x, n1.y, n1.z, n1.w};
#pragma unroll
            for (int kt = 0; kt < 4; ++kt) {
                f32x4 acc; acc[0] = pv[kt][0] * X[kt][0] + bflo(nw[2 * kt]); acc[1] = pv[kt][1] * X[kt][1] + bfhi(nw[2 * kt]); acc[2] = pv[kt][2] * X[kt][2] + bflo(nw[2 * kt + 1]); acc[3] = pv[kt][3] * X[kt][3] + bfhi(nw[2 * kt + 1]);
                acc = __builtin_amdgcn_mfma_f32_16x16x32_bf16(qa[kt][0], xb0, acc, 0, 0, 0);
                acc = __builtin_amdgcn_mfma_f32_16x16x32_bf16(qa[kt][1], xb1, acc, 0, 0, 0);
                X[kt] = acc;
            }
            asm volatile("s_waitcnt lgkmcnt(0)" ::: "memory");
        }
    }
    __syncthreads();
}
__device__ __forceinline__ void rwkv_out_wave(Frame& F, int unit) {
    const int n = unit & 63, bh = unit >> 6, h = bh & 15, b = bh >> 4;
    const int lane = F.lane, li = lane & 15, g = lane >> 4;
    const bf16_t* Z = (const bf16_t*)(F.ws + WS_Z); const float* mu = IN_F(10);
    const bf16_t* wg = (const bf16_t*)(F.ws + WS_LORA) + 2 * 1024 * 96;
    const unsigned char* co = (const unsigned char*)F.out;
    const bf16x8* xf = (const bf16x8*)(F.ws + WS_XF + (size_t)unit * 8192) + lane;
    bf16x8 xa[4][2];
#pragma unroll
    for (int vt = 0; vt < 4; ++vt) { xa[vt][0] = xf[(vt * 2) * 64]; xa[vt][1] = xf[(vt * 2 + 1) * 64]; }
    const float* lnw = IN_F(19) + h * 64; const float* lnb = IN_F(20) + h * 64;
#pragma unroll
    for (int tt = 0; tt < 4; ++tt) {
        const size_t row = (size_t)b * SEQ + (size_t)n * 64 + 16 * tt + li; const bool hp = (n * 64 + 16 * tt + li) > 0;
        const bf16x8* rf = (const bf16x8*)(co + RWC_RWF + (size_t)unit * 8192) + (tt * 2) * 64 + lane;
        const bf16x8 r0 = rf[0], r1 = rf[64];
        const bf16x8* yf = (const bf16x8*)(co + RWC_Y0F + (size_t)unit * 8192) + (tt * 64 + lane) * 2;
        const u32x4 y0 = __builtin_bit_cast(u32x4, yf[0]), y1 = __builtin_bit_cast(u32x4, yf[1]);
        const unsigned yw[8] = {y0.x, y0.y, y0.z, y0.w, y1.x, y1.y, y1.z, y1.w};
        f32x4 ya[4];
#pragma unroll
        for (int vt = 0; vt < 4; ++vt) {
            f32x4 acc; acc[0] = bflo(yw[2 * vt]); acc[1] = bfhi(yw[2 * vt]); acc[2] = bflo(yw[2 * vt + 1]); acc[3] = bfhi(yw[2 * vt + 1]);
            acc = __builtin_amdgcn_mfma_f32_16x16x32_bf16(xa[vt][0], r0, acc, 0, 0, 0);
            ya[vt] = __builtin_amdgcn_mfma_f32_16x16x32_bf16(xa[vt][1], r1, acc, 0, 0, 0);
        }
        float s = 0.f;
#pragma unroll
        for (int vt = 0; vt < 4; ++vt) s += (ya[vt][0] + ya[vt][1]) + (ya[vt][2] + ya[vt][3]);
        s += __shfl_xor(s, 16); s += __shfl_xor(s, 32);
        const float mean = s * (1.0f / 64.0f); float qv = 0.f;
#pragma unroll
        for (int vt = 0; vt < 4; ++vt) { const f32x4 d = ya[vt] - mean; qv += (d[0] * d[0] + d[1] * d[1]) + (d[2] * d[2] + d[3] * d[3]); }
        qv += __shfl_xor(qv, 16); qv += __shfl_xor(qv, 32);
        const float rstd = rsqrtf(qv * (1.0f / 64.0f) + 64e-5f);
        const float bon = ((const float*)(F.ws + WS_BON))[(size_t)unit * 64 + 16 * tt + li];
#pragma unroll
        for (int vt = 0; vt < 4; ++vt) {
            const int vc = 16 * vt + 4 * g, zc = ZO_VW + h * 64 + vc;
            const u32x2 cu = *(const u32x2*)(Z + row * ZC + zc); u32x2 pu = {0u, 0u}; if (hp) pu = *(const u32x2*)(Z + (row - 1) * ZC + zc);
            const f32x4 m4 = *(const f32x4*)(mu + (zc - ZO_RW)), w4 = *(const f32x4*)(lnw + vc), b4 = *(const f32x4*)(lnb + vc);
            f32x4 vw; { const float c0 = bflo(cu.x), c1 = bfhi(cu.x), c2 = bflo(cu.y), c3 = bfhi(cu.y);
                vw[0] = c0 + (bflo(pu.x) - c0) * m4[0]; vw[1] = c1 + (bfhi(pu.x) - c1) * m4[1]; vw[2] = c2 + (bflo(pu.y) - c2) * m4[2]; vw[3] = c3 + (bfhi(pu.y) - c3) * m4[3]; }
            bf16_t* yp = (bf16_t*)(F.ws + WS_Y) + row * 2048 + 1024 + h * 64 + vc;
            const u32x2 gu = *(const u32x2*)yp; const f32x4 gv = {bflo(gu.x), bfhi(gu.x), bflo(gu.y), bfhi(gu.y)};
            const f32x4 o = (((ya[vt] - mean) * rstd) * w4 + b4 + vw * bon) * gv;
            u32x2 wv; wv.x = cvtpk(o[0], o[1]); wv.y = cvtpk(o[2], o[3]);
            *(u32x2*)yp = wv;
        }
    }
}

struct Args { const float* in[26]; float* out; unsigned char* ws; int ph_lo, ph_hi, li, pad; };
constexpr int N_PHASES = 12;
#ifndef MK_ONE_LAUNCH
#define MK_ONE_LAUNCH 1
#endif

__global__ void __launch_bounds__(NTHR, 2) fwd_kernel(Args args) {
    extern __shared__ __attribute__((aligned(16))) unsigned char lds_raw[];
    Frame F;
    F.lds = (LAS unsigned char*)lds_raw;
    F.MISC = (volatile LAS unsigned*)(F.lds + MISC_OFF);
    F.tid = threadIdx.x; F.lane = F.tid & 63; F.wave = __builtin_amdgcn_readfirstlane(F.tid >> 6);
    F.G = gridDim.x; { const int bx = blockIdx.x; F.vcu = (F.G % 8 == 0) ? (bx % 8) * (F.G / 8) + bx / 8 : bx; }
    F.in = args.in; F.out = args.out; F.ws = args.ws; F.ctl = (unsigned*)(args.ws + WS_CTL);
    for (int u = F.tid; u < (LDS_BYTES - LDSCTL_OFF) / 4; u += NTHR) ((LAS unsigned*)(F.lds + LDSCTL_OFF))[u] = 0u;
    __syncthreads();
    XcdBarrier bar; bar.bar = F.ctl + CW_BAR; bar.x = 0; bar.st = nullptr;
    if (MK_ONE_LAUNCH) bar = xcd_barrier_post(F.ctl + CW_BAR, F.MISC + 8);
    const int lo = args.ph_lo, hi = args.ph_hi;
#ifndef PHMASK
#define PHMASK 0xFFF
#endif
#define IN(k) (((PHMASK >> (k)) & 1) && lo <= (k) && (k) < hi)
#ifndef DUPMASK
#define DUPMASK 0x0
#endif
#define REP(k) _Pragma("unroll") for (int rep_ = 0; rep_ < (((DUPMASK >> (k)) & 1) ? 2 : 1); ++rep_)
#define DUPN(k) (((DUPMASK >> (k)) & 1) ? 2 : 1)
#define SEAM(k) do { if (IN(k)) xcd_barrier(bar); } while (0)
    float* mod = (float*)(F.ctl + CW_MOD);
    bf16_t* U = (bf16_t*)(F.ws + WS_U); bf16_t* Zb = (bf16_t*)(F.ws + WS_Z); bf16_t* Yb = (bf16_t*)(F.ws + WS_Y);

    if (IN(0)) {
        p0_ada(F, 1.0f);
        if (F.vcu >= 192) p0_small(F, 192);
        { const int gw_ = F.vcu * NWAVES + F.wave, NGW_ = F.G * NWAVES; p0_transposes(F, TR_WIN_LO, TR_WIN_HI - TR_WIN_LO, gw_, NGW_); }
        p0_wait_ada(F, 48u * 4u);
        norm_mod_rows(F, IN_F(0), IN_F(5), 2048, 0, U);
    } SEAM(1);
    if (IN(2)) REP(2) {
        pg8::Gemm g{U, (const bf16_t*)(F.ws + WS_WIN), M, ZC, D, D, D, 0}; pg8::StaticOrder S; S.init(M, ZC, F.G, (int)blockIdx.x);
        pg8::EpiZ E{Zb, (const float*)(F.ws + WS_ROPE), (const float*)(F.ws + WS_ROPE) + (size_t)M * 128, IN_F(9)};
        pg8::gemm_phase<pg8::EpiZ, true, true>(F.lds, g, S, E);
        constexpr int NU_ = (M / 256) * (ZC / 256), TAIL0_ = NU_ % 256;
        if (TAIL0_ != 0 && (int)blockIdx.x >= TAIL0_) p0_transposes(F, TR_MO_LO, TR_MO_HI - TR_MO_LO, ((int)blockIdx.x - TAIL0_) * NWAVES + F.wave, (256 - TAIL0_) * NWAVES);
    } SEAM(2);
    if (IN(3)) { for (int u = F.vcu; u < 256 * DUPN(3); u += F.G) ret_kv_unit(F, u & 255); for (int u = F.vcu; u < 256 * DUPN(12); u += F.G) rwkv_chunk_unit(F, u & 255); } SEAM(3);
    if (IN(4)) {
        constexpr int F1A = 3072;
        if (F.vcu < 96) { ret_scan(F, 96); p0_transposes(F, TR_F1_LO + F1A, (TR_F1_HI - TR_F1_LO) - F1A, F.vcu * NWAVES + F.wave, 96 * NWAVES); }
        else if (F.vcu < 128) rwkv_scan_block(F, F.vcu - 96);
        else {
            pg8::Gemm g{(const bf16_t*)(F.ws + WS_SG), (const bf16_t*)(F.ws + WS_LORA) + 2 * 1024 * 96, M, 1024, 256, 256, 256, 0};
            pg8::StaticOrder S; S.init(M, 1024, F.G - 128, F.vcu - 128);
            pg8::EpiPlain<2048, 1024> E{Yb}; pg8::gemm_phase<pg8::EpiPlain<2048, 1024>, false, true>(F.lds, g, S, E);
            p0_transposes(F, TR_F1_LO, F1A, (F.vcu - 128) * NWAVES + F.wave, 128 * NWAVES);
        }
    } SEAM(4);
    if (IN(5)) { for (int u = F.vcu; u < 256 * DUPN(5); u += F.G) ret_out_unit(F, u & 255); for (int u = F.vcu * NWAVES + F.wave; u < 2048 * DUPN(13); u += F.G * NWAVES) rwkv_out_wave(F, u & 2047); } SEAM(5);
    if (IN(6)) REP(6) {
        pg8::StaticOrder S; S.init(M, D, F.G, (int)blockIdx.x);
        pg8::Gemm g{Yb, (const bf16_t*)(F.ws + WS_WMRG), M, D, D, D, D, 16};
        pg8::EpiMerge E{Zb, U}; pg8::gemm_phase<pg8::EpiMerge, false, true>(F.lds, g, S, E);
    } SEAM(6);
    if (IN(7)) {
        pg8::Gemm g{U, (const bf16_t*)(F.ws + WS_WO), M, D, D, D, D, 0}; pg8::StaticOrder S; S.init(M, D, F.G, (int)blockIdx.x);
        if (DUPN(7) == 2) { pg8::EpiNull E0; pg8::gemm_phase<pg8::EpiNull, false, true>(F.lds, g, S, E0); }
        pg8::EpiResNorm<0> E{IN_F(0), F.out, mod + 4096, IN_F(6), mod + 6144, U, (float*)(F.ws + WS_ROPE), F.ctl + CW_CNT};
        pg8::gemm_phase<pg8::EpiResNorm<0>, false, true>(F.lds, g, S, E);
    } SEAM(7);
    if (IN(9)) REP(9) {
        pg8::Gemm g{U, (const bf16_t*)(F.ws + WS_WF1), M, FF2, D, D, D, 0}; pg8::StaticOrder S; S.init(M, FF2, F.G, (int)blockIdx.x);
        pg8::EpiSwiglu E{Zb}; pg8::gemm_phase<pg8::EpiSwiglu, true, true>(F.lds, g, S, E);
        constexpr int NU_ = (M / 256) * (FF2 / 256), TAIL0_ = NU_ % 256;
        if (TAIL0_ != 0 && (int)blockIdx.x >= TAIL0_) p0_transposes(F, TR_F2_LO, TR_F2_HI - TR_F2_LO, ((int)blockIdx.x - TAIL0_) * NWAVES + F.wave, (256 - TAIL0_) * NWAVES);
    } SEAM(9);
    if (IN(10)) {
        pg8::Gemm g{Zb, (const bf16_t*)(F.ws + WS_WF2), M, D, FFH, FFH, FFH, 0}; pg8::StaticOrder S; S.init(M, D, F.G, (int)blockIdx.x);
        if (DUPN(10) == 2) { pg8::EpiNull E0; pg8::gemm_phase<pg8::EpiNull, false, true>(F.lds, g, S, E0); }
        pg8::EpiResNorm<1> E{F.out, F.out, mod + 10240, IN_F(7), mod, nullptr, (float*)(F.ws + WS_ROPE) + 8 * 8192, F.ctl + CW_CNT + 32 * 64};
        pg8::gemm_phase<pg8::EpiResNorm<1>, false, true>(F.lds, g, S, E);
    }
#undef IN
#undef SEAM
}

extern "C" void kernel_launch(void* const* d_in, const int* in_sizes, int n_in, void* d_out, int out_size, void* d_ws, size_t ws_size, hipStream_t stream) {
    static int grid = 0;
    if (grid == 0) {
        if (n_in != 26 || out_size != M * D || ws_size < WS_END) { fprintf(stderr, "kernel_launch: unexpected shapes n_in %d out %d ws %zu\n", n_in, out_size, ws_size); grid = -1; return; }
        int dev = 0, cus = 0, per_cu = 0;
        if (hipGetDevice(&dev) != hipSuccess || hipDeviceGetAttribute(&cus, hipDeviceAttributeMultiprocessorCount, dev) != hipSuccess) { grid = -1; return; }
        if (hipFuncSetAttribute((const void*)fwd_kernel, hipFuncAttributeMaxDynamicSharedMemorySize, LDS_BYTES) != hipSuccess) { fprintf(stderr, "kernel_launch: hipFuncSetAttribute failed\n"); grid = -1; return; }
        if (hipOccupancyMaxActiveBlocksPerMultiprocessor(&per_cu, (const void*)fwd_kernel, NTHR, LDS_BYTES) != hipSuccess || per_cu < 1) { fprintf(stderr, "kernel_launch: occupancy query says %d\n", per_cu); per_cu = 1; }
        (void)hipGetLastError();
        grid = cus;
    }
    if (grid < 0) return;
    (void)hipMemsetAsync((char*)d_ws + WS_CTL, 0, CTL_ZERO_BYTES, stream);
    Args a{};
    for (int i = 0; i < 26; ++i) a.in[i] = (const float*)d_in[i];
    a.out = (float*)d_out; a.ws = (unsigned char*)d_ws;
#if MK_ONE_LAUNCH
    a.ph_lo = 0; a.ph_hi = N_PHASES; a.li = 0;
    hipLaunchKernelGGL(fwd_kernel, dim3(grid), dim3(NTHR), LDS_BYTES, stream, a);
#else
    for (int p = 0; p < N_PHASES; ++p) { a.ph_lo = p; a.ph_hi = p + 1; a.li = p; hipLaunchKernelGGL(fwd_kernel, dim3(grid), dim3(NTHR), LDS_BYTES, stream, a); }
#endif
}
```

Measured before the change: 1.259 ms.

## Replace grid seams with fine-grained dependency counters and rebalance phase work

Removes the global barriers after the scan and merge phases and replaces them with per-panel and per-dependency atomic counters, so consumers start as soon as their specific producers finish. It also reassigns work by XCD (the scan split into two halves per head, the gate GEMM and ret_scan on shared blocks, transposes spread out), permutes N-tile order in the input GEMM, and batches epilogue loads while staging retention and RWKV output through LDS for coalesced stores. The risks are spin-wait overhead, a timeout-bounded wait that can silently continue past a missing dependency, and extra register pressure from the prefetched epilogue data.

```diff
diff --git a/kernel.hip b/kernel.hip
--- a/kernel.hip
+++ b/kernel.hip
@@ -34,7 +34,7 @@
 constexpr size_t WS_Z = 202 * MiB;
 constexpr size_t WS_END = 386 * MiB;
 constexpr size_t WS_SF = WS_WIN;
-constexpr int CW_TMO = 0, CW_CODE = 1, CW_ADA = 64, CW_Q0 = 128, CW_Q1 = 192, CW_Q2 = 256, CW_Q3 = 320, CW_BAR = 4096, CW_CNT = 8192, CW_MOD = 16384, CW_RSS1 = 49152, CW_RSS2 = 57344;
+constexpr int CW_TMO = 0, CW_CODE = 1, CW_ADA = 64, CW_Q0 = 128, CW_Q1 = 192, CW_Q2 = 256, CW_Q3 = 320, CW_PANEL = 1024, CW_DRET = 2048, CW_DSCAN = 2304, CW_DGATE = 3072, CW_BAR = 4096, CW_CNT = 8192, CW_MOD = 16384, CW_RSS1 = 49152, CW_RSS2 = 57344;
 
 constexpr int RING_BYTES = 143360;
 constexpr int LDSCTL_OFF = RING_BYTES, MISC_OFF = LDSCTL_OFF + 320;
@@ -117,10 +117,47 @@
             xb_add(&bar[XB_XGEN(b.x)], 1u);
             asm volatile("s_waitcnt vmcnt(0)" ::: "memory");
         } else {
+            { const unsigned rank = old - gen * nloc + 1u; if (rank == (nloc >> 1) || rank == nloc - (nloc >> 3)) asm volatile("buffer_wbl2 sc1" ::: "memory"); }
             XB_SPIN(xb_ld(&bar[XB_XGEN(b.x)]) == gen, bar);
             __builtin_amdgcn_fence(__ATOMIC_ACQUIRE, "agent");
             asm volatile("s_waitcnt vmcnt(0)" ::: "memory");
         }
+    }
+    __syncthreads();
+}
+
+__device__ __forceinline__ void panel_barrier(unsigned* cnt, unsigned target) {
+    asm volatile("s_waitcnt vmcnt(0)" ::: "memory");
+    __syncthreads();
+    if (threadIdx.x == 0) {
+        __builtin_amdgcn_fence(__ATOMIC_RELEASE, "agent");
+        asm volatile("s_waitcnt vmcnt(0)" ::: "memory");
+        (void)__hip_atomic_fetch_add(cnt, 1u, __ATOMIC_RELAXED, __HIP_MEMORY_SCOPE_AGENT);
+        unsigned sp = 0;
+        while (__hip_atomic_load(cnt, __ATOMIC_RELAXED, __HIP_MEMORY_SCOPE_AGENT) < target) { __builtin_amdgcn_s_sleep(2); if (++sp > (1u << 22)) break; }
+        __builtin_amdgcn_fence(__ATOMIC_ACQUIRE, "agent");
+        asm volatile("s_waitcnt vmcnt(0)" ::: "memory");
+    }
+    __syncthreads();
+}
+
+__device__ __forceinline__ void dep_signal(unsigned* c0, unsigned* c1) {
+    asm volatile("s_waitcnt vmcnt(0)" ::: "memory");
+    __syncthreads();
+    if (threadIdx.x == 0) {
+        __builtin_amdgcn_fence(__ATOMIC_RELEASE, "agent");
+        asm volatile("s_waitcnt vmcnt(0)" ::: "memory");
+        (void)__hip_atomic_fetch_add(c0, 1u, __ATOMIC_RELAXED, __HIP_MEMORY_SCOPE_AGENT);
+        if (c1) (void)__hip_atomic_fetch_add(c1, 1u, __ATOMIC_RELAXED, __HIP_MEMORY_SCOPE_AGENT);
+    }
+}
+__device__ __forceinline__ void dep_wait3(unsigned* c0, unsigned t0, unsigned* c1, unsigned t1, unsigned* c2, unsigned t2) {
+    if (threadIdx.x == 0) {
+        unsigned sp = 0;
+        while (__hip_atomic_load(c0, __ATOMIC_RELAXED, __HIP_MEMORY_SCOPE_AGENT) < t0 || (c1 && __hip_atomic_load(c1, __ATOMIC_RELAXED, __HIP_MEMORY_SCOPE_AGENT) < t1) ||
+               (c2 && __hip_atomic_load(c2, __ATOMIC_RELAXED, __HIP_MEMORY_SCOPE_AGENT) < t2)) { __builtin_amdgcn_s_sleep(4); if (++sp > (1u << 22)) break; }
+        __builtin_amdgcn_fence(__ATOMIC_ACQUIRE, "agent");
+        asm volatile("s_waitcnt vmcnt(0)" ::: "memory");
     }
     __syncthreads();
 }
@@ -132,14 +169,15 @@
 __host__ __device__ __forceinline__ int perm32(int rho) { const int n = rho >> 4, i = rho & 15; return 8 * (i >> 2) + 4 * n + (i & 3); }
 struct Unit { int pm, pn; };
 struct Gemm { const bf16_t* A; const bf16_t* Bt; int M, N, K, lda, ldb, tmid; };
+__host__ __device__ __forceinline__ int zperm46(int p) { if (p < 23) return p < 4 ? p : (p < 15 ? p + 4 : p + 15); const int q = p - 23; return q < 4 ? q + 4 : (q < 15 ? q + 15 : q + 23); }
 struct StaticOrder {
-    int nM, nN, nwg, G, c;
-    __device__ void init(int M_, int N_, int G_, int c_) { nM = M_ / BM; nN = N_ / BM; nwg = nM * nN; G = G_; c = c_; }
+    int nM, nN, nwg, G, c, zp;
+    __device__ void init(int M_, int N_, int G_, int c_) { nM = M_ / BM; nN = N_ / BM; nwg = nM * nN; G = G_; c = c_; zp = 0; }
     __device__ bool next(int i, Unit& u) const {
         const long L = (long)i * G + c; if (L >= nwg) return false;
         int wgid = (int)L; { const int q = nwg / NXCD, r = nwg % NXCD, xcd = wgid % NXCD, off = wgid / NXCD; wgid = (xcd < r ? xcd * (q + 1) : r * (q + 1) + (xcd - r) * q) + off; }
         const int nig = WGM * nN, gid = wgid / nig, fm = gid * WGM, gsz = (nM - fm) < WGM ? (nM - fm) : WGM;
-        u.pm = fm + ((wgid % nig) % gsz); u.pn = (wgid % nig) / gsz; return true;
+        u.pm = fm + ((wgid % nig) % gsz); u.pn = (wgid % nig) / gsz; if (zp) u.pn = zperm46(u.pn); return true;
     }
 };
 template <class Epi, bool ALIGN_EPI, bool SP2>
@@ -270,14 +308,22 @@
         f32x4 bg00, bg01, bg10, bg11;
         if (isg) { const float* bp = bg + (col0 - ZO_GATE); bg00 = *(const f32x4*)bp; bg01 = *(const f32x4*)(bp + 4); bg10 = *(const f32x4*)(bp + HALF); bg11 = *(const f32x4*)(bp + HALF + 4); }
 #pragma unroll
-        for (int ai = 0; ai < 2; ++ai)
+        for (int ai = 0; ai < 2; ++ai) {
+            f32x4 tc0[4], tc1[4], ts0[4], ts1[4];
 #pragma unroll
             for (int m = 0; m < 4; ++m) {
+                if (rot && (m & 1) == 0) {
+#pragma unroll
+                    for (int mm = m; mm < m + 2; ++mm) {
+                        const int rw = row0 + ai * HALF + mm * 16;
+                        const float* pc = rc + (size_t)rw * 128 + wc * 32 + 8 * fq; const float* ps = rs + (size_t)rw * 128 + wc * 32 + 8 * fq;
+                        tc0[mm] = *(const f32x4*)pc; tc1[mm] = *(const f32x4*)(pc + 4); ts0[mm] = *(const f32x4*)ps; ts1[mm] = *(const f32x4*)(ps + 4);
+                    }
+                }
                 const int row = row0 + ai * HALF + m * 16;
                 f32x4 v00 = acc[ai][0][m][0], v01 = acc[ai][0][m][1], v10 = acc[ai][1][m][0], v11 = acc[ai][1][m][1];
                 if (rot) {
-                    const float* pc = rc + (size_t)row * 128 + wc * 32 + 8 * fq; const float* ps = rs + (size_t)row * 128 + wc * 32 + 8 * fq;
-                    const f32x4 c0 = *(const f32x4*)pc, c1 = *(const f32x4*)(pc + 4), s0 = *(const f32x4*)ps, s1 = *(const f32x4*)(ps + 4);
+                    const f32x4 c0 = tc0[m], c1 = tc1[m], s0 = ts0[m], s1 = ts1[m];
                     const f32x4 a0 = v00 * c0 - v10 * s0, b0 = v00 * s0 + v10 * c0, a1 = v01 * c1 - v11 * s1, b1 = v01 * s1 + v11 * c1;
                     v00 = a0 * sc; v10 = b0 * sc; v01 = a1 * sc; v11 = b1 * sc;
                 }
@@ -290,6 +336,7 @@
                 w1.x = cvtpk(v10[0], v10[1]); w1.y = cvtpk(v10[2], v10[3]); w1.z = cvtpk(v11[0], v11[1]); w1.w = cvtpk(v11[2], v11[3]);
                 __builtin_nontemporal_store(w0, (u32x4*)rowp); __builtin_nontemporal_store(w1, (u32x4*)(rowp + HALF));
             }
+        }
     }
 };
 #define LD4F(basep, boff) (*(const f32x4*)((const char*)(basep) + (unsigned)(boff)))
@@ -319,6 +366,13 @@
     __device__ __forceinline__ void operator()(f32x4 (&acc)[2][2][4][2], const Unit& u, int wr, int wc, int fr, int fq) const {
         const int row0 = u.pm * BM + wr * 64 + fr, col0 = u.pn * BM + wc * 32 + 8 * fq;
         unsigned zo = ((unsigned)row0 * ZC + ZO_GATE + 2048 + col0) * 2u, oo = ((unsigned)row0 * 2048 + col0) * 2u; asm volatile("" : "+v"(zo), "+v"(oo));
+        u32x4 zg[2][4][2];
+#pragma unroll
+        for (int ai = 0; ai < 2; ++ai)
+#pragma unroll
+            for (int m = 0; m < 4; ++m)
+#pragma unroll
+                for (int bj = 0; bj < 2; ++bj) zg[ai][m][bj] = *(const u32x4*)((const char*)Z + (zo + (unsigned)((ai * HALF + m * 16) * ZC + bj * HALF) * 2u));
 #pragma unroll
         for (int ai = 0; ai < 2; ++ai) {
 #pragma unroll
@@ -326,7 +380,7 @@
 #pragma unroll
                 for (int bj = 0; bj < 2; ++bj) {
                     const int rb = ai * HALF + m * 16;
-                    const u32x4 zb = *(const u32x4*)((const char*)Z + (zo + (unsigned)(rb * ZC + bj * HALF) * 2u));
+                    const u32x4 zb = zg[ai][m][bj];
                     const f32x4 a0 = acc[ai][bj][m][0], a1 = acc[ai][bj][m][1];
                     u32x4 w; w.x = cvtpk(a0[0] * bflo(zb.x), a0[1] * bfhi(zb.x)); w.y = cvtpk(a0[2] * bflo(zb.y), a0[3] * bfhi(zb.y)); w.z = cvtpk(a1[0] * bflo(zb.z), a1[1] * bfhi(zb.z)); w.w = cvtpk(a1[2] * bflo(zb.w), a1[3] * bfhi(zb.w));
                     *(u32x4*)((char*)O + (oo + (unsigned)(rb * 2048 + bj * HALF) * 2u)) = w;
@@ -486,7 +540,8 @@
 __device__ __forceinline__ void p0_ada(Frame& F, float wscale) {
     const float* c = IN_F(1); const float* w = IN_F(3); const float* bA = IN_F(4);
     float* mod = (float*)(F.ctl + CW_MOD);
-    for (int item = F.vcu; item < 48 * 4; item += F.G) {
+    const int ai_ = ((F.vcu & 31) < 24) ? (F.vcu >> 5) * 24 + (F.vcu & 31) : 192;
+    for (int item = ai_; item < 48 * 4; item += 192) {
         const int cg = item % 48, ksg = item / 48, ks = ksg * 8 + F.wave, col = cg * 256 + F.lane * 4;
         const float s0 = siluf_(c[ks * 64 + F.lane]), s1 = siluf_(c[2048 + ks * 64 + F.lane]);
         f32x4 a0 = {0.f, 0.f, 0.f, 0.f}, a1 = {0.f, 0.f, 0.f, 0.f};
@@ -521,6 +576,7 @@
     asm volatile("s_waitcnt vmcnt(0)" ::: "memory");
 }
 constexpr int TI0 = 32 * 183, TI1 = 16 * 32, TI2 = 16 * 32, TI3 = 32 * 32, TI4 = 32 * 176, TI5 = 88 * 32;
+constexpr int F1G = 2048;
 constexpr int TR_WIN_LO = 0, TR_WIN_HI = TI0, TR_MO_LO = TI0, TR_MO_HI = TI0 + TI1 + TI2 + TI3, TR_F1_LO = TR_MO_HI, TR_F1_HI = TR_MO_HI + TI4, TR_F2_LO = TR_F1_HI, TR_F2_HI = TR_F1_HI + TI5;
 struct TrItem { const float* src; int Ns, k0, n0; bf16_t* dst; int dpitch, drow, dk0; };
 __device__ __forceinline__ TrItem tr_decode(Frame& F, int it) {
@@ -568,8 +624,8 @@
         if (ia >= n) break;
     }
 }
-__device__ __forceinline__ void p0_small(Frame& F, int v0) {
-    const int gt = (F.vcu - v0) * NTHR + F.tid, NT = (F.G - v0) * NTHR;
+__device__ __forceinline__ void p0_small(Frame& F, int wi) {
+    const int gt = wi * NTHR + F.tid, NT = 64 * NTHR;
     bf16_t* lt = (bf16_t*)(F.ws + WS_LORA);
     for (int it = gt; it < 12288 + 12288 + 32768; it += NT) {
         const float* src; int kc, col, KK; bf16_t* dst;
@@ -610,19 +666,25 @@
 __device__ __forceinline__ void norm_mod_rows(Frame& F, const float* src, const float* gain, int sc_off, int sh_off, bf16_t* dst) {
     const float* mod = (const float*)(F.ctl + CW_MOD);
     const int gw = F.vcu * NWAVES + F.wave, NGW = F.G * NWAVES;
-    f32x4 v[8], nx[8], cg[8], ch[8];
+    f32x4 v[8], nx[8], nx2[8], cg[8], ch[8];
     if (gw < M) {
 #pragma unroll
         for (int j = 0; j < 8; ++j) nx[j] = __builtin_nontemporal_load((const f32x4*)(src + (size_t)gw * D) + F.lane + 64 * j);
+    }
+    if (gw + NGW < M) {
+#pragma unroll
+        for (int j = 0; j < 8; ++j) nx2[j] = __builtin_nontemporal_load((const f32x4*)(src + (size_t)(gw + NGW) * D) + F.lane + 64 * j);
     }
     int cur_b = -1;
     for (int row = gw; row < M; row += NGW) {
         float ss = 0.f;
 #pragma unroll
         for (int j = 0; j < 8; ++j) { v[j] = nx[j]; ss += (v[j][0] * v[j][0] + v[j][1] * v[j][1]) + (v[j][2] * v[j][2] + v[j][3] * v[j][3]); }
-        if (row + NGW < M) {
-#pragma unroll
-            for (int j = 0; j < 8; ++j) nx[j] = __builtin_nontemporal_load((const f32x4*)(src + (size_t)(row + NGW) * D) + F.lane + 64 * j);
+#pragma unroll
+        for (int j = 0; j < 8; ++j) nx[j] = nx2[j];
+        if (row + 2 * NGW < M) {
+#pragma unroll
+            for (int j = 0; j < 8; ++j) nx2[j] = __builtin_nontemporal_load((const f32x4*)(src + (size_t)(row + 2 * NGW) * D) + F.lane + 64 * j);
         }
         const int bt = row / SEQ;
         if (bt != cur_b) {
@@ -703,19 +765,19 @@
         *(u32x4*)(SF + ((size_t)(w * 16 + d) * 64 + lane) * 8) = o;
     }
 }
-__device__ __forceinline__ void ret_scan(Frame& F, int nblk) {
-    for (int gt = F.vcu * NTHR + F.tid; gt < 65536; gt += nblk * NTHR) {
+__device__ __forceinline__ void ret_scan(Frame& F, int nblk, int wi) {
+    for (int gt = wi * NTHR + F.tid; gt < 65536; gt += nblk * NTHR) {
     const int bh = gt >> 13, off = gt & 8191, h = bh & 3;
     const float cd = exp2f(128.0f * ret_lg2(h));
     u32x4* p = (u32x4*)(F.ws + WS_SF) + (size_t)bh * 32 * 8192 + off;
     float s[8];
 #pragma unroll
     for (int e = 0; e < 8; ++e) s[e] = 0.f;
-#pragma unroll 8
+#pragma unroll 16
     for (int n = 0; n < 32; ++n) {
-        const u32x4 kv = __builtin_nontemporal_load(p + (size_t)n * 8192);
+        const u32x4 kv = p[(size_t)n * 8192];
         u32x4 o; o.x = cvtpk(s[0], s[1]); o.y = cvtpk(s[2], s[3]); o.z = cvtpk(s[4], s[5]); o.w = cvtpk(s[6], s[7]);
-        __builtin_nontemporal_store(o, p + (size_t)n * 8192);
+        p[(size_t)n * 8192] = o;
         s[0] = s[0] * cd + bflo(kv.x); s[1] = s[1] * cd + bfhi(kv.x); s[2] = s[2] * cd + bflo(kv.y); s[3] = s[3] * cd + bfhi(kv.y);
         s[4] = s[4] * cd + bflo(kv.z); s[5] = s[5] * cd + bfhi(kv.z); s[6] = s[6] * cd + bflo(kv.w); s[7] = s[7] * cd + bfhi(kv.w);
     }
@@ -770,6 +832,9 @@
 #pragma unroll
     for (int ks = 0; ks < 8; ++ks) qn[ks] = *(const bf16x8*)(zq + 32 * ks + 8 * g);
     __syncthreads();
+    u32x4 gst[8];
+#pragma unroll
+    for (int i = 0; i < 8; ++i) gst[i] = *(const u32x4*)(Z + (row0 + c0 + 2 * i + (lane >> 5)) * ZC + ZO_G + 256 * h + (lane & 31) * 8);
     for (int st2 = 0; 2 * st2 <= w; ++st2) {
         f32x4 X0 = {0.f, 0.f, 0.f, 0.f}, X1 = {0.f, 0.f, 0.f, 0.f};
         const bool has1 = (2 * st2 + 1 <= w);
@@ -807,14 +872,28 @@
     for (int d = 0; d < 16; ++d) { const f32x4 dd = acc[d] - mean; qv += (dd[0] * dd[0] + dd[1] * dd[1]) + (dd[2] * dd[2] + dd[3] * dd[3]); }
     qv += __shfl_xor(qv, 16); qv += __shfl_xor(qv, 32);
     const float rstd = rsqrtf(qv * (1.0f / 256.0f) + 1e-5f);
-    bf16_t* Y = (bf16_t*)(F.ws + WS_Y);
-#pragma unroll
-    for (int d = 0; d < 16; ++d) {
-        const int col = 256 * h + 16 * d + 4 * g;
-        const u32x2 gz = *(const u32x2*)(Z + myrow * ZC + ZO_G + col);
-        const f32x4 o = (acc[d] - mean) * rstd;
-        u32x2 wv; wv.x = cvtpk(o[0] * siluf_(bflo(gz.x)), o[1] * siluf_(bfhi(gz.x))); wv.y = cvtpk(o[2] * siluf_(bflo(gz.y)), o[3] * siluf_(bfhi(gz.y)));
-        *(u32x2*)(Y + myrow * 2048 + col) = wv;
+    __syncthreads();
+    {
+        constexpr int GP = 528;
+        LAS unsigned char* wl = F.lds + w * 17600;
+#pragma unroll
+        for (int i = 0; i < 8; ++i) *(LAS u32x4*)(wl + (2 * i + (lane >> 5)) * GP + (lane & 31) * 16) = gst[i];
+        asm volatile("s_waitcnt lgkmcnt(0)" ::: "memory");
+#pragma unroll
+        for (int d = 0; d < 16; ++d) {
+            LAS u32x2* gp = (LAS u32x2*)(wl + li * GP + (16 * d + 4 * g) * 2);
+            const u32x2 gz = *gp;
+            const f32x4 o = (acc[d] - mean) * rstd;
+            u32x2 wv; wv.x = cvtpk(o[0] * siluf_(bflo(gz.x)), o[1] * siluf_(bfhi(gz.x))); wv.y = cvtpk(o[2] * siluf_(bflo(gz.y)), o[3] * siluf_(bfhi(gz.y)));
+            *gp = wv;
+        }
+        asm volatile("s_waitcnt lgkmcnt(0)" ::: "memory");
+        bf16_t* Y = (bf16_t*)(F.ws + WS_Y);
+#pragma unroll
+        for (int i = 0; i < 8; ++i) {
+            const int r = 2 * i + (lane >> 5);
+            *(u32x4*)(Y + (row0 + c0 + r) * 2048 + 256 * h + (lane & 31) * 8) = *(const LAS u32x4*)(wl + r * GP + (lane & 31) * 16);
+        }
     }
     __syncthreads();
 }
@@ -1107,84 +1186,130 @@
 #undef RW_S0
 #undef RW_ZLOAD
 }
-constexpr int SC_R = 8, SC_D = 6, SC_SLOT = 16896;
-__device__ __forceinline__ void rwkv_scan_block(Frame& F, int bh) {
+constexpr int SC_D = 8, SC_SLOT = 16896;
+struct ScanRegs { bf16x8 qa[4][2]; f32x4 pv[4]; u32x4 n0, n1; };
+__device__ __forceinline__ void scan_fetch(ScanRegs& r, const LAS unsigned char* sl, int vs, int lane, int g) {
+#pragma unroll
+    for (int kt = 0; kt < 4; ++kt) { r.qa[kt][0] = *(const LAS bf16x8*)(sl + (kt * 2) * 1024 + lane * 16); r.qa[kt][1] = *(const LAS bf16x8*)(sl + (kt * 2 + 1) * 1024 + lane * 16); r.pv[kt] = *(const LAS f32x4*)(sl + 16384 + (16 * kt + 4 * g) * 4); }
+    r.n0 = *(const LAS u32x4*)(sl + 8192 + (vs * 2) * 1024 + lane * 16); r.n1 = *(const LAS u32x4*)(sl + 8192 + (vs * 2 + 1) * 1024 + lane * 16);
+}
+__device__ __forceinline__ void scan_compute(f32x4 (&X)[4], const ScanRegs& r, unsigned char* ws, size_t unit, int vs, int lane) {
+    const bf16x8 xb0 = pack8(X[0], X[1]), xb1 = pack8(X[2], X[3]);
+    bf16x8* xo = (bf16x8*)(ws + WS_XF + unit * 8192) + (vs * 2) * 64 + lane;
+    xo[0] = xb0; xo[64] = xb1;
+    const unsigned nw[8] = {r.n0.x, r.n0.y, r.n0.z, r.n0.w, r.n1.x, r.n1.y, r.n1.z, r.n1.w};
+#pragma unroll
+    for (int kt = 0; kt < 4; ++kt) {
+        f32x4 acc; acc[0] = r.pv[kt][0] * X[kt][0] + bflo(nw[2 * kt]); acc[1] = r.pv[kt][1] * X[kt][1] + bfhi(nw[2 * kt]); acc[2] = r.pv[kt][2] * X[kt][2] + bflo(nw[2 * kt + 1]); acc[3] = r.pv[kt][3] * X[kt][3] + bfhi(nw[2 * kt + 1]);
+        acc = __builtin_amdgcn_mfma_f32_16x16x32_bf16(r.qa[kt][0], xb0, acc, 0, 0, 0);
+        acc = __builtin_amdgcn_mfma_f32_16x16x32_bf16(r.qa[kt][1], xb1, acc, 0, 0, 0);
+        X[kt] = acc;
+    }
+}
+__device__ __forceinline__ void rwkv_scan_block(Frame& F, int bh, int hv) {
     const int lane = F.lane, g = lane >> 4, w = F.wave;
     LAS unsigned char* lds = F.lds;
     const unsigned char* co = (const unsigned char*)F.out;
     const size_t u0 = (size_t)bh * 64;
     if (w >= 4) {
         const int j = w - 4;
-#define SC_ISSUE(m_) do { const size_t un_ = u0 + (m_); LAS unsigned char* sl_ = lds + ((m_) % SC_R) * SC_SLOT; \
-            const unsigned char* q_ = co + RWC_QTF + un_ * 8192 + lane * 16; const unsigned char* n_ = co + RWC_NTF + un_ * 8192 + (j * 64 + lane) * 32; \
-            __builtin_amdgcn_global_load_lds((const unsigned*)(q_ + (2 * j) * 1024), (LAS unsigned*)(sl_ + (2 * j) * 1024), 16, 0, 0); \
-            __builtin_amdgcn_global_load_lds((const unsigned*)(q_ + (2 * j + 1) * 1024), (LAS unsigned*)(sl_ + (2 * j + 1) * 1024), 16, 0, 0); \
-            __builtin_amdgcn_global_load_lds((const unsigned*)(n_), (LAS unsigned*)(sl_ + 8192 + (2 * j) * 1024), 16, 0, 0); \
-            __builtin_amdgcn_global_load_lds((const unsigned*)(n_ + 16), (LAS unsigned*)(sl_ + 8192 + (2 * j + 1) * 1024), 16, 0, 0); \
-            __builtin_amdgcn_global_load_lds((const unsigned*)(F.ws + WS_P63 + (un_ * 64 + lane) * 4), (LAS unsigned*)(sl_ + 16384), 4, 0, 0); } while (0)
-#pragma unroll
-        for (int m = 0; m < SC_D; ++m) SC_ISSUE(m);
-        for (int n = 0; n < 64; ++n) {
-            if (n + SC_D <= 64) asm volatile("s_waitcnt vmcnt(25)" ::: "memory"); else asm volatile("s_waitcnt vmcnt(0)" ::: "memory");
-            __builtin_amdgcn_s_barrier();
-            if (n + SC_D < 64) SC_ISSUE(n + SC_D);
-        }
-#undef SC_ISSUE
-        asm volatile("s_waitcnt vmcnt(0)" ::: "memory");
+        u32x4 bq0[SC_D], bq1[SC_D], bn0[SC_D]; float bp[SC_D];
+        const int nt_dst = 8192 + ((2 * hv + (j >> 1)) * 2 + (lane & 1)) * 1024 + ((j & 1) * 32 + (lane >> 1)) * 16;
+#define SC_LOAD(m_, i_) do { const size_t un_ = u0 + (m_); \
+            const u32x4* q_ = (const u32x4*)(co + RWC_QTF + un_ * 8192) + lane; const u32x4* n_ = (const u32x4*)(co + RWC_NTF + un_ * 8192) + hv * 256 + j * 64 + lane; \
+            bq0[i_] = q_[(2 * j) * 64]; bq1[i_] = q_[(2 * j + 1) * 64]; bn0[i_] = n_[0]; \
+            bp[i_] = ((const float*)(F.ws + WS_P63))[un_ * 64 + lane]; } while (0)
+#pragma unroll
+        for (int i = 0; i < SC_D; ++i) SC_LOAD(i, i);
+        for (int n0 = 0; n0 < 64; n0 += SC_D) {
+#pragma unroll
+            for (int i = 0; i < SC_D; ++i) {
+                const int n = n0 + i;
+                LAS unsigned char* sl = lds + (n % 3) * SC_SLOT;
+                *(LAS u32x4*)(sl + (2 * j) * 1024 + lane * 16) = bq0[i]; *(LAS u32x4*)(sl + (2 * j + 1) * 1024 + lane * 16) = bq1[i];
+                *(LAS u32x4*)(sl + nt_dst) = bn0[i];
+                *(LAS float*)(sl + 16384 + lane * 4) = bp[i];
+                { const int m_ = (n + SC_D < 64) ? n + SC_D : 63; SC_LOAD(m_, i); }
+                asm volatile("s_waitcnt lgkmcnt(0)" ::: "memory");
+                __builtin_amdgcn_s_barrier();
+            }
+        }
+#undef SC_LOAD
+        __builtin_amdgcn_s_barrier();
+    } else if (w < 2) {
+        const int vs = 2 * hv + w;
+        f32x4 X[4];
+#pragma unroll
+        for (int i = 0; i < 4; ++i) X[i] = (f32x4){0.f, 0.f, 0.f, 0.f};
+        ScanRegs ra, rb;
+        __builtin_amdgcn_s_barrier(); asm volatile("" ::: "memory");
+        scan_fetch(ra, lds + 0 * SC_SLOT, vs, lane, g);
+        for (int n = 0; n < 64; n += 2) {
+            asm volatile("s_waitcnt lgkmcnt(0)" ::: "memory");
+            __builtin_amdgcn_s_barrier(); asm volatile("" ::: "memory"); __builtin_amdgcn_sched_barrier(0);
+            scan_fetch(rb, lds + ((n + 1) % 3) * SC_SLOT, vs, lane, g);
+            __builtin_amdgcn_sched_barrier(0);
+            scan_compute(X, ra, F.ws, u0 + n, vs, lane);
+            __builtin_amdgcn_sched_barrier(0);
+            asm volatile("s_waitcnt lgkmcnt(0)" ::: "memory");
+            __builtin_amdgcn_s_barrier(); asm volatile("" ::: "memory"); __builtin_amdgcn_sched_barrier(0);
+            if (n + 2 < 64) scan_fetch(ra, lds + ((n + 2) % 3) * SC_SLOT, vs, lane, g);
+            __builtin_amdgcn_sched_barrier(0);
+            scan_compute(X, rb, F.ws, u0 + n + 1, vs, lane);
+            __builtin_amdgcn_sched_barrier(0);
+        }
     } else {
-        const int vs = w;
-        f32x4 X[4];
-#pragma unroll
-        for (int i = 0; i < 4; ++i) X[i] = (f32x4){0.f, 0.f, 0.f, 0.f};
-        for (int n = 0; n < 64; ++n) {
-            __builtin_amdgcn_s_barrier();
-            asm volatile("" ::: "memory");
-            const LAS unsigned char* sl = lds + (n % SC_R) * SC_SLOT;
-            bf16x8 qa[4][2]; f32x4 pv[4];
-#pragma unroll
-            for (int kt = 0; kt < 4; ++kt) { qa[kt][0] = *(const LAS bf16x8*)(sl + (kt * 2) * 1024 + lane * 16); qa[kt][1] = *(const LAS bf16x8*)(sl + (kt * 2 + 1) * 1024 + lane * 16); pv[kt] = *(const LAS f32x4*)(sl + 16384 + (16 * kt + 4 * g) * 4); }
-            const u32x4 n0 = *(const LAS u32x4*)(sl + 8192 + (vs * 2) * 1024 + lane * 16), n1 = *(const LAS u32x4*)(sl + 8192 + (vs * 2 + 1) * 1024 + lane * 16);
-            const bf16x8 xb0 = pack8(X[0], X[1]), xb1 = pack8(X[2], X[3]);
-            bf16x8* xo = (bf16x8*)(F.ws + WS_XF + (u0 + n) * 8192) + (vs * 2) * 64 + lane;
-            xo[0] = xb0; xo[64] = xb1;
-            const unsigned nw[8] = {n0.x, n0.y, n0.z, n0.w, n1.x, n1.y, n1.z, n1.w};
-#pragma unroll
-            for (int kt = 0; kt < 4; ++kt) {
-                f32x4 acc; acc[0] = pv[kt][0] * X[kt][0] + bflo(nw[2 * kt]); acc[1] = pv[kt][1] * X[kt][1] + bfhi(nw[2 * kt]); acc[2] = pv[kt][2] * X[kt][2] + bflo(nw[2 * kt + 1]); acc[3] = pv[kt][3] * X[kt][3] + bfhi(nw[2 * kt + 1]);
-                acc = __builtin_amdgcn_mfma_f32_16x16x32_bf16(qa[kt][0], xb0, acc, 0, 0, 0);
-                acc = __builtin_amdgcn_mfma_f32_16x16x32_bf16(qa[kt][1], xb1, acc, 0, 0, 0);
-                X[kt] = acc;
-            }
-            asm volatile("s_waitcnt lgkmcnt(0)" ::: "memory");
-        }
-    }
-    __syncthreads();
-}
+        for (int n = 0; n < 65; ++n) __builtin_amdgcn_s_barrier();
+    }
+    __syncthreads();
+}
+constexpr int RO_PITCH = 136, RO_ZT = 0, RO_GT = 65 * RO_PITCH, RO_WAVE = 17600;
 __device__ __forceinline__ void rwkv_out_wave(Frame& F, int unit) {
     const int n = unit & 63, bh = unit >> 6, h = bh & 15, b = bh >> 4;
     const int lane = F.lane, li = lane & 15, g = lane >> 4;
     const bf16_t* Z = (const bf16_t*)(F.ws + WS_Z); const float* mu = IN_F(10);
-    const bf16_t* wg = (const bf16_t*)(F.ws + WS_LORA) + 2 * 1024 * 96;
     const unsigned char* co = (const unsigned char*)F.out;
+    LAS unsigned char* wl = F.lds + F.wave * RO_WAVE;
+    const size_t row0 = (size_t)b * SEQ + (size_t)n * 64;
+    bf16_t* Yh = (bf16_t*)(F.ws + WS_Y) + 1024 + h * 64;
+    const int rr = lane >> 3, ch = lane & 7;
+    u32x4 zst[9], gst[8];
+#pragma unroll
+    for (int i = 0; i < 9; ++i) {
+        const int r = 8 * i + rr;
+        zst[i] = (u32x4){0u, 0u, 0u, 0u};
+        if (r <= 64 && (r > 0 || n > 0)) zst[i] = *(const u32x4*)(Z + (row0 - 1 + r) * ZC + ZO_VW + h * 64 + ch * 8);
+    }
+#pragma unroll
+    for (int i = 0; i < 8; ++i) gst[i] = *(const u32x4*)(Yh + (row0 + 8 * i + rr) * 2048 + ch * 8);
     const bf16x8* xf = (const bf16x8*)(F.ws + WS_XF + (size_t)unit * 8192) + lane;
-    bf16x8 xa[4][2];
+    bf16x8 xa[4][2], rf[4][2], yf[4][2]; float bon[4];
 #pragma unroll
     for (int vt = 0; vt < 4; ++vt) { xa[vt][0] = xf[(vt * 2) * 64]; xa[vt][1] = xf[(vt * 2 + 1) * 64]; }
+#pragma unroll
+    for (int tt = 0; tt < 4; ++tt) {
+        const bf16x8* rp = (const bf16x8*)(co + RWC_RWF + (size_t)unit * 8192) + (tt * 2) * 64 + lane;
+        rf[tt][0] = rp[0]; rf[tt][1] = rp[64];
+        const bf16x8* yp = (const bf16x8*)(co + RWC_Y0F + (size_t)unit * 8192) + (tt * 64 + lane) * 2;
+        yf[tt][0] = yp[0]; yf[tt][1] = yp[1];
+        bon[tt] = ((const float*)(F.ws + WS_BON))[(size_t)unit * 64 + 16 * tt + li];
+    }
+#pragma unroll
+    for (int i = 0; i < 9; ++i) { const int r = 8 * i + rr; if (r <= 64) { LAS u32x2* d = (LAS u32x2*)(wl + RO_ZT + r * RO_PITCH + ch * 16); d[0] = (u32x2){zst[i].x, zst[i].y}; d[1] = (u32x2){zst[i].z, zst[i].w}; } }
+#pragma unroll
+    for (int i = 0; i < 8; ++i) { LAS u32x2* d = (LAS u32x2*)(wl + RO_GT + (8 * i + rr) * RO_PITCH + ch * 16); d[0] = (u32x2){gst[i].x, gst[i].y}; d[1] = (u32x2){gst[i].z, gst[i].w}; }
+    asm volatile("s_waitcnt lgkmcnt(0)" ::: "memory");
     const float* lnw = IN_F(19) + h * 64; const float* lnb = IN_F(20) + h * 64;
 #pragma unroll
     for (int tt = 0; tt < 4; ++tt) {
-        const size_t row = (size_t)b * SEQ + (size_t)n * 64 + 16 * tt + li; const bool hp = (n * 64 + 16 * tt + li) > 0;
-        const bf16x8* rf = (const bf16x8*)(co + RWC_RWF + (size_t)unit * 8192) + (tt * 2) * 64 + lane;
-        const bf16x8 r0 = rf[0], r1 = rf[64];
-        const bf16x8* yf = (const bf16x8*)(co + RWC_Y0F + (size_t)unit * 8192) + (tt * 64 + lane) * 2;
-        const u32x4 y0 = __builtin_bit_cast(u32x4, yf[0]), y1 = __builtin_bit_cast(u32x4, yf[1]);
+        const u32x4 y0 = __builtin_bit_cast(u32x4, yf[tt][0]), y1 = __builtin_bit_cast(u32x4, yf[tt][1]);
         const unsigned yw[8] = {y0.x, y0.y, y0.z, y0.w, y1.x, y1.y, y1.z, y1.w};
         f32x4 ya[4];
 #pragma unroll
         for (int vt = 0; vt < 4; ++vt) {
             f32x4 acc; acc[0] = bflo(yw[2 * vt]); acc[1] = bfhi(yw[2 * vt]); acc[2] = bflo(yw[2 * vt + 1]); acc[3] = bfhi(yw[2 * vt + 1]);
-            acc = __builtin_amdgcn_mfma_f32_16x16x32_bf16(xa[vt][0], r0, acc, 0, 0, 0);
-            ya[vt] = __builtin_amdgcn_mfma_f32_16x16x32_bf16(xa[vt][1], r1, acc, 0, 0, 0);
+            acc = __builtin_amdgcn_mfma_f32_16x16x32_bf16(xa[vt][0], rf[tt][0], acc, 0, 0, 0);
+            ya[vt] = __builtin_amdgcn_mfma_f32_16x16x32_bf16(xa[vt][1], rf[tt][1], acc, 0, 0, 0);
         }
         float s = 0.f;
 #pragma unroll
@@ -1195,20 +1320,28 @@
         for (int vt = 0; vt < 4; ++vt) { const f32x4 d = ya[vt] - mean; qv += (d[0] * d[0] + d[1] * d[1]) + (d[2] * d[2] + d[3] * d[3]); }
         qv += __shfl_xor(qv, 16); qv += __shfl_xor(qv, 32);
         const float rstd = rsqrtf(qv * (1.0f / 64.0f) + 64e-5f);
-        const float bon = ((const float*)(F.ws + WS_BON))[(size_t)unit * 64 + 16 * tt + li];
+        const int tr = 16 * tt + li;
 #pragma unroll
         for (int vt = 0; vt < 4; ++vt) {
-            const int vc = 16 * vt + 4 * g, zc = ZO_VW + h * 64 + vc;
-            const u32x2 cu = *(const u32x2*)(Z + row * ZC + zc); u32x2 pu = {0u, 0u}; if (hp) pu = *(const u32x2*)(Z + (row - 1) * ZC + zc);
-            const f32x4 m4 = *(const f32x4*)(mu + (zc - ZO_RW)), w4 = *(const f32x4*)(lnw + vc), b4 = *(const f32x4*)(lnb + vc);
-            f32x4 vw; { const float c0 = bflo(cu.x), c1 = bfhi(cu.x), c2 = bflo(cu.y), c3 = bfhi(cu.y);
-                vw[0] = c0 + (bflo(pu.x) - c0) * m4[0]; vw[1] = c1 + (bfhi(pu.x) - c1) * m4[1]; vw[2] = c2 + (bflo(pu.y) - c2) * m4[2]; vw[3] = c3 + (bfhi(pu.y) - c3) * m4[3]; }
-            bf16_t* yp = (bf16_t*)(F.ws + WS_Y) + row * 2048 + 1024 + h * 64 + vc;
-            const u32x2 gu = *(const u32x2*)yp; const f32x4 gv = {bflo(gu.x), bfhi(gu.x), bflo(gu.y), bfhi(gu.y)};
-            const f32x4 o = (((ya[vt] - mean) * rstd) * w4 + b4 + vw * bon) * gv;
+            const int vc = 16 * vt + 4 * g;
+            const f32x4 m4 = *(const f32x4*)(mu + 2048 + h * 64 + vc), w4 = *(const f32x4*)(lnw + vc), b4 = *(const f32x4*)(lnb + vc);
+            const u32x2 c_ = *(const LAS u32x2*)(wl + RO_ZT + (tr + 1) * RO_PITCH + vc * 2), p_ = *(const LAS u32x2*)(wl + RO_ZT + tr * RO_PITCH + vc * 2);
+            LAS u32x2* gp = (LAS u32x2*)(wl + RO_GT + tr * RO_PITCH + vc * 2);
+            const u32x2 g_ = *gp;
+            f32x4 vw; { const float c0 = bflo(c_.x), c1 = bfhi(c_.x), c2 = bflo(c_.y), c3 = bfhi(c_.y);
+                vw[0] = c0 + (bflo(p_.x) - c0) * m4[0]; vw[1] = c1 + (bfhi(p_.x) - c1) * m4[1]; vw[2] = c2 + (bflo(p_.y) - c2) * m4[2]; vw[3] = c3 + (bfhi(p_.y) - c3) * m4[3]; }
+            const f32x4 gv = {bflo(g_.x), bfhi(g_.x), bflo(g_.y), bfhi(g_.y)};
+            const f32x4 o = (((ya[vt] - mean) * rstd) * w4 + b4 + vw * bon[tt]) * gv;
             u32x2 wv; wv.x = cvtpk(o[0], o[1]); wv.y = cvtpk(o[2], o[3]);
-            *(u32x2*)yp = wv;
-        }
+            *gp = wv;
+        }
+    }
+    asm volatile("s_waitcnt lgkmcnt(0)" ::: "memory");
+#pragma unroll
+    for (int i = 0; i < 8; ++i) {
+        const LAS u32x2* sp = (const LAS u32x2*)(wl + RO_GT + (8 * i + rr) * RO_PITCH + ch * 16);
+        const u32x2 lo = sp[0], hi = sp[1];
+        *(u32x4*)(Yh + (row0 + 8 * i + rr) * 2048 + ch * 8) = (u32x4){lo.x, lo.y, hi.x, hi.y};
     }
 }
 
@@ -1246,36 +1379,46 @@
 
     if (IN(0)) {
         p0_ada(F, 1.0f);
-        if (F.vcu >= 192) p0_small(F, 192);
+        if ((F.vcu & 31) >= 24) p0_small(F, (F.vcu >> 5) * 8 + (F.vcu & 31) - 24);
         { const int gw_ = F.vcu * NWAVES + F.wave, NGW_ = F.G * NWAVES; p0_transposes(F, TR_WIN_LO, TR_WIN_HI - TR_WIN_LO, gw_, NGW_); }
         p0_wait_ada(F, 48u * 4u);
         norm_mod_rows(F, IN_F(0), IN_F(5), 2048, 0, U);
     } SEAM(1);
     if (IN(2)) REP(2) {
-        pg8::Gemm g{U, (const bf16_t*)(F.ws + WS_WIN), M, ZC, D, D, D, 0}; pg8::StaticOrder S; S.init(M, ZC, F.G, (int)blockIdx.x);
+        pg8::Gemm g{U, (const bf16_t*)(F.ws + WS_WIN), M, ZC, D, D, D, 0}; pg8::StaticOrder S; S.init(M, ZC, F.G, (int)blockIdx.x); S.zp = 1;
         pg8::EpiZ E{Zb, (const float*)(F.ws + WS_ROPE), (const float*)(F.ws + WS_ROPE) + (size_t)M * 128, IN_F(9)};
         pg8::gemm_phase<pg8::EpiZ, true, true>(F.lds, g, S, E);
         constexpr int NU_ = (M / 256) * (ZC / 256), TAIL0_ = NU_ % 256;
-        if (TAIL0_ != 0 && (int)blockIdx.x >= TAIL0_) p0_transposes(F, TR_MO_LO, TR_MO_HI - TR_MO_LO, ((int)blockIdx.x - TAIL0_) * NWAVES + F.wave, (256 - TAIL0_) * NWAVES);
+        if (TAIL0_ != 0 && (int)blockIdx.x >= TAIL0_) p0_transposes(F, TR_MO_LO, (TR_MO_HI - TR_MO_LO) + F1G, ((int)blockIdx.x - TAIL0_) * NWAVES + F.wave, (256 - TAIL0_) * NWAVES);
     } SEAM(2);
     if (IN(3)) { for (int u = F.vcu; u < 256 * DUPN(3); u += F.G) ret_kv_unit(F, u & 255); for (int u = F.vcu; u < 256 * DUPN(12); u += F.G) rwkv_chunk_unit(F, u & 255); } SEAM(3);
     if (IN(4)) {
-        constexpr int F1A = 3072;
-        if (F.vcu < 96) { ret_scan(F, 96); p0_transposes(F, TR_F1_LO + F1A, (TR_F1_HI - TR_F1_LO) - F1A, F.vcu * NWAVES + F.wave, 96 * NWAVES); }
-        else if (F.vcu < 128) rwkv_scan_block(F, F.vcu - 96);
-        else {
+        constexpr int F1C = 2560;
+        const int xg = F.vcu >> 5, r = F.vcu & 31;
+        if (r < 8) { rwkv_scan_block(F, xg * 4 + (r >> 1), r & 1); if (MK_ONE_LAUNCH) dep_signal(F.ctl + CW_DSCAN + 16 * (xg * 4 + (r >> 1)), nullptr); }
+        else if (r < 24) {
+            const int gi = xg * 16 + (r - 8);
             pg8::Gemm g{(const bf16_t*)(F.ws + WS_SG), (const bf16_t*)(F.ws + WS_LORA) + 2 * 1024 * 96, M, 1024, 256, 256, 256, 0};
-            pg8::StaticOrder S; S.init(M, 1024, F.G - 128, F.vcu - 128);
+            pg8::StaticOrder S; S.init(M, 1024, 128, gi);
             pg8::EpiPlain<2048, 1024> E{Yb}; pg8::gemm_phase<pg8::EpiPlain<2048, 1024>, false, true>(F.lds, g, S, E);
-            p0_transposes(F, TR_F1_LO, F1A, (F.vcu - 128) * NWAVES + F.wave, 128 * NWAVES);
-        }
-    } SEAM(4);
-    if (IN(5)) { for (int u = F.vcu; u < 256 * DUPN(5); u += F.G) ret_out_unit(F, u & 255); for (int u = F.vcu * NWAVES + F.wave; u < 2048 * DUPN(13); u += F.G * NWAVES) rwkv_out_wave(F, u & 2047); } SEAM(5);
+            ret_scan(F, 128, gi);
+            if (MK_ONE_LAUNCH) { pg8::Unit u0; (void)S.next(0, u0); dep_signal(F.ctl + CW_DRET + 16 * (gi >> 4), F.ctl + CW_DGATE + 4 * (u0.pm * 4 + u0.pn)); }
+            p0_transposes(F, TR_F1_LO + F1G + F1C, (TR_F1_HI - TR_F1_LO) - F1G - F1C, gi * NWAVES + F.wave, 128 * NWAVES);
+        } else { const int ci = xg * 8 + (r - 24); p0_transposes(F, TR_F1_LO + F1G, F1C, ci * NWAVES + F.wave, 64 * NWAVES); }
+    }
+    if (IN(5)) {
+        if (MK_ONE_LAUNCH) dep_wait3(F.ctl + CW_DRET + 16 * (F.vcu >> 5), 16u, nullptr, 0u, nullptr, 0u);
+        ret_out_unit(F, F.vcu & 255);
+        if (MK_ONE_LAUNCH) { const int bhw = F.vcu >> 3, pa = (bhw >> 4) * 16 + (F.vcu & 7) * 2, pn = (bhw & 15) >> 2;
+            dep_wait3(F.ctl + CW_DSCAN + 16 * bhw, 2u, F.ctl + CW_DGATE + 4 * (pa * 4 + pn), 1u, F.ctl + CW_DGATE + 4 * ((pa + 1) * 4 + pn), 1u); }
+        rwkv_out_wave(F, (F.vcu * NWAVES + F.wave) & 2047);
+    } SEAM(5);
     if (IN(6)) REP(6) {
         pg8::StaticOrder S; S.init(M, D, F.G, (int)blockIdx.x);
         pg8::Gemm g{Yb, (const bf16_t*)(F.ws + WS_WMRG), M, D, D, D, D, 16};
         pg8::EpiMerge E{Zb, U}; pg8::gemm_phase<pg8::EpiMerge, false, true>(F.lds, g, S, E);
-    } SEAM(6);
+        if (MK_ONE_LAUNCH && IN(7)) { pg8::Unit u0; if (S.next(0, u0)) panel_barrier(F.ctl + CW_PANEL + 16 * u0.pm, 8u); }
+    }
     if (IN(7)) {
         pg8::Gemm g{U, (const bf16_t*)(F.ws + WS_WO), M, D, D, D, D, 0}; pg8::StaticOrder S; S.init(M, D, F.G, (int)blockIdx.x);
         if (DUPN(7) == 2) { pg8::EpiNull E0; pg8::gemm_phase<pg8::EpiNull, false, true>(F.lds, g, S, E0); }
```

Result: faster. 1.226 ms (-2.6%).
